# Performance work log

Hardware: AMD Instinct MI355X
Metric: run time of the kernel (lower is better)

The kernel has to match this reference:

```python
"""Conditioned hybrid decoder trunk: DEPTH pre-norm residual layers over all SEQ positions, all mixers causal.

Even layers: one adaLN-modulated RMSNorm, then ONE combined input projection whose columns are split between
  A) multi-head latent attention (low-rank q and kv compression, decoupled rotary key shared by all heads) and
  B) gated DeltaNet (short causal depthwise conv on q/k/v, L2-normed q/k, per-head decay, delta-rule state, chunked),
  head-group outputs concatenated into ONE output projection.
Odd layers: the same adaLN-modulated pre-norm, then
  C) gated linear attention (GLA) with a low-rank per-channel forget gate (chunked), its own output projection.
Every layer then runs an adaLN-modulated SwiGLU FFN. Each sub-layer: h = RMSNorm(x)*(1+scale)+shift, x += gate*f(h),
with (shift, scale, gate) = Linear(SiLU(c)). One final RMSNorm.

Inputs: x (BATCH, SEQ, D_MODEL) f32, c (BATCH, D_MODEL) f32, positions (BATCH, SEQ) int32, plus weights.
Output: (BATCH, SEQ, D_MODEL).
"""
import math
import jax, jax.numpy as jnp
from jax import lax
import numpy as np

D_MODEL = 2048
BATCH = 1
SEQ = 8192
DEPTH = 4

MLA_HEADS = 8
MLA_NOPE_DIM = 128
MLA_ROPE_DIM = 64
MLA_V_DIM = 128
MLA_QK_DIM = MLA_NOPE_DIM + MLA_ROPE_DIM
MLA_Q_RANK = 512
MLA_KV_RANK = 512
ROPE_THETA = 10000.0
ATTN_BLOCK = 128
GDN_HEADS = 8
GDN_HEAD_DIM = 128
GDN_DIM = GDN_HEADS * GDN_HEAD_DIM
GDN_CONV = 4
GDN_CHUNK = 64
GLA_HEADS = 4
GLA_KEY_DIM = D_MODEL // 2
GLA_VALUE_DIM = D_MODEL
GLA_HEAD_K = GLA_KEY_DIM // GLA_HEADS
GLA_HEAD_V = GLA_VALUE_DIM // GLA_HEADS
GLA_GATE_RANK = 16
GLA_GATE_NORMALIZER = 16.0
GLA_CHUNK = 64
D_FF = -(-8 * D_MODEL // (3 * 256)) * 256
MLA_IN = MLA_Q_RANK + MLA_KV_RANK + MLA_ROPE_DIM
GDN_IN = 4 * GDN_DIM + 2 * GDN_HEADS
EVEN_IN = MLA_IN + GDN_IN
EVEN_MIX = MLA_HEADS * MLA_V_DIM + GDN_DIM
GLA_IN = 2 * GLA_KEY_DIM + 2 * GLA_VALUE_DIM + GLA_GATE_RANK
N_EVEN = (DEPTH + 1) // 2
N_ODD = DEPTH // 2
EPS = 1e-6


def rms_norm(x, gain):
    xf = x.astype(jnp.float32)
    y = xf * lax.rsqrt(jnp.mean(xf * xf, axis=-1, keepdims=True) + EPS)
    return (y * gain.astype(jnp.float32)).astype(x.dtype)


def l2_norm(x):
    xf = x.astype(jnp.float32)
    return xf * lax.rsqrt(jnp.sum(xf * xf, axis=-1, keepdims=True) + EPS)


def split_cols(t, sizes):
    return jnp.split(t, np.cumsum(sizes)[:-1].tolist(), axis=-1)


def ada_modulation(c, w, b):
    m = (jax.nn.silu(c) @ w + b)[:, None, :]
    return jnp.split(m, 3, axis=-1)


def rope_tables(positions):
    half = MLA_ROPE_DIM // 2
    inv_freq = ROPE_THETA ** (-jnp.arange(half, dtype=jnp.float32) / half)
    ang = positions.astype(jnp.float32)[..., None] * inv_freq
    return jnp.cos(ang), jnp.sin(ang)


def apply_rope(x, cos, sin):
    x1, x2 = jnp.split(x.astype(jnp.float32), 2, axis=-1)
    return jnp.concatenate([x1 * cos - x2 * sin, x2 * cos + x1 * sin], axis=-1)


def causal_depthwise_conv(x, w):
    k_width, s = w.shape[0], x.shape[1]
    xp = jnp.pad(x, ((0, 0), (k_width - 1, 0), (0, 0)))
    y = xp[:, 0:s] * w[0]
    for j in range(1, k_width):
        y = y + xp[:, j:j + s] * w[j]
    return y


def causal_block_attention(q, k, v):
    b, h, s, dqk = q.shape
    nb = s // ATTN_BLOCK
    scale = 1.0 / math.sqrt(dqk)
    qb = jnp.moveaxis(q.reshape(b, h, nb, ATTN_BLOCK, dqk), 2, 0)
    kpos = jnp.arange(s)

    def one_block(args):
        q_blk, i = args
        qpos = i * ATTN_BLOCK + jnp.arange(ATTN_BLOCK)
        sc = jnp.einsum('bhqd,bhkd->bhqk', q_blk, k) * scale
        sc = jnp.where(kpos[None, :] <= qpos[:, None], sc, -jnp.inf)
        p = jax.nn.softmax(sc, axis=-1)
        return jnp.einsum('bhqk,bhkd->bhqd', p, v)

    o = lax.map(one_block, (qb, jnp.arange(nb)))
    return jnp.moveaxis(o, 0, 2).reshape(b, h, s, v.shape[-1])


def mla_branch(c_q, c_kv, k_rope, cos, sin, q_norm, w_uq, kv_norm, w_ukv):
    b, s, _ = c_q.shape
    q = (rms_norm(c_q, q_norm) @ w_uq).reshape(b, s, MLA_HEADS, MLA_QK_DIM)
    kv = (rms_norm(c_kv, kv_norm) @ w_ukv).reshape(b, s, MLA_HEADS, MLA_NOPE_DIM + MLA_V_DIM)
    q_nope, q_rope = q[..., :MLA_NOPE_DIM], q[..., MLA_NOPE_DIM:]
    k_nope, v = kv[..., :MLA_NOPE_DIM], kv[..., MLA_NOPE_DIM:]
    q_rope = apply_rope(q_rope, cos[:, :, None, :], sin[:, :, None, :])
    k_rope = apply_rope(k_rope, cos, sin)
    q = jnp.concatenate([q_nope.astype(jnp.float32), q_rope], axis=-1)
    k = jnp.concatenate([k_nope.astype(jnp.float32),
                         jnp.broadcast_to(k_rope[:, :, None, :], (b, s, MLA_HEADS, MLA_ROPE_DIM))], axis=-1)
    o = causal_block_attention(q.transpose(0, 2, 1, 3), k.transpose(0, 2, 1, 3),
                               v.astype(jnp.float32).transpose(0, 2, 1, 3))
    return o.transpose(0, 2, 1, 3).reshape(b, s, MLA_HEADS * MLA_V_DIM)


def gated_delta_rule_chunked(q, k, v, g, beta):
    b, h, s, dk = q.shape
    dv = v.shape[-1]
    cs, n = GDN_CHUNK, s // GDN_CHUNK
    q = q * (1.0 / math.sqrt(dk))
    q, k, v = (t.reshape(b, h, n, cs, t.shape[-1]) for t in (q, k, v))
    g, beta = g.reshape(b, h, n, cs), beta.reshape(b, h, n, cs)
    gc = jnp.cumsum(g, axis=-1)
    incl = jnp.tril(jnp.ones((cs, cs), dtype=bool))
    strict = jnp.tril(jnp.ones((cs, cs), dtype=bool), -1)
    decay = jnp.exp(jnp.where(incl, gc[..., :, None] - gc[..., None, :], -jnp.inf))
    k_beta = k * beta[..., None]
    lower = jnp.where(strict, jnp.einsum('bhnid,bhnjd->bhnij', k_beta, k) * decay, 0.0)
    t_mat = jnp.eye(cs, dtype=q.dtype) + lower
    rhs = jnp.concatenate([v * beta[..., None], k_beta * jnp.exp(gc)[..., None]], axis=-1)
    sol = lax.linalg.triangular_solve(t_mat, rhs, left_side=True, lower=True, unit_diagonal=True)
    u, w = sol[..., :dv], sol[..., dv:]
    intra = jnp.einsum('bhnid,bhnjd->bhnij', q, k) * decay
    g_last = gc[..., -1]
    k_dec = k * jnp.exp(g_last[..., None] - gc)[..., None]
    q_dec = q * jnp.exp(gc)[..., None]

    def step(state, inp):
        q_d, k_d, u_c, w_c, a_c, gl = inp
        v_new = u_c - jnp.einsum('bhcd,bhde->bhce', w_c, state)
        o = jnp.einsum('bhcd,bhde->bhce', q_d, state) + jnp.einsum('bhij,bhje->bhie', a_c, v_new)
        state = state * jnp.exp(gl)[..., None, None] + jnp.einsum('bhcd,bhce->bhde', k_d, v_new)
        return state, o

    xs = tuple(jnp.moveaxis(t, 2, 0) for t in (q_dec, k_dec, u, w, intra, g_last))
    _, o = lax.scan(step, jnp.zeros((b, h, dk, dv), q.dtype), xs)
    return jnp.moveaxis(o, 0, 2).reshape(b, h, s, dv)


def gdn_branch(qkv, z, b_logit, a_logit, conv_w, a_log, dt_bias, norm_g):
    bsz, s, _ = qkv.shape
    qkv = jax.nn.silu(causal_depthwise_conv(qkv, conv_w))
    q, k, v = jnp.split(qkv, 3, axis=-1)
    heads = lambda t: t.reshape(bsz, s, GDN_HEADS, GDN_HEAD_DIM)
    q, k = l2_norm(heads(q)), l2_norm(heads(k))
    v = heads(v).astype(jnp.float32)
    beta = jax.nn.sigmoid(b_logit.astype(jnp.float32))
    g = -jnp.exp(a_log.astype(jnp.float32)) * jax.nn.softplus(a_logit.astype(jnp.float32) + dt_bias)
    o = gated_delta_rule_chunked(q.transpose(0, 2, 1, 3), k.transpose(0, 2, 1, 3), v.transpose(0, 2, 1, 3),
                                 g.transpose(0, 2, 1), beta.transpose(0, 2, 1))
    o = rms_norm(o.transpose(0, 2, 1, 3), norm_g) * jax.nn.silu(heads(z).astype(jnp.float32))
    return o.reshape(bsz, s, GDN_DIM)


def ab_mixer(h, cos, sin, w_in, q_norm, w_uq, kv_norm, w_ukv, conv_w, a_log, dt_bias, gdn_norm, w_out):
    proj = h @ w_in
    c_q, c_kv, k_rope, qkv, z, b_logit, a_logit = split_cols(
        proj, [MLA_Q_RANK, MLA_KV_RANK, MLA_ROPE_DIM, 3 * GDN_DIM, GDN_DIM, GDN_HEADS, GDN_HEADS])
    o_a = mla_branch(c_q, c_kv, k_rope, cos, sin, q_norm, w_uq, kv_norm, w_ukv)
    o_b = gdn_branch(qkv, z, b_logit, a_logit, conv_w, a_log, dt_bias, gdn_norm)
    return jnp.concatenate([o_a, o_b], axis=-1).astype(h.dtype) @ w_out


def gla_chunked(q, k, v, gk):
    b, h, s, dk = q.shape
    dv = v.shape[-1]
    cs, n = GLA_CHUNK, s // GLA_CHUNK
    q = q * (1.0 / math.sqrt(dk))
    chunks = lambda t: jnp.moveaxis(t.reshape(b, h, n, cs, t.shape[-1]), 2, 0)
    bc = jnp.cumsum(gk.reshape(b, h, n, cs, dk), axis=3)
    causal = jnp.tril(jnp.ones((cs, cs), dtype=bool))[:, :, None]

    def step(state, inp):
        q_c, k_c, v_c, b_c = inp
        o_inter = jnp.einsum('bhcd,bhde->bhce', q_c * jnp.exp(b_c), state)
        rel = jnp.exp(jnp.where(causal, b_c[:, :, :, None, :] - b_c[:, :, None, :, :], -jnp.inf))
        scores = jnp.einsum('bhid,bhjd,bhijd->bhij', q_c, k_c, rel)
        o = o_inter + jnp.einsum('bhij,bhje->bhie', scores, v_c)
        b_last = b_c[:, :, -1:, :]
        state = state * jnp.exp(b_last[:, :, 0, :, None]) + jnp.einsum('bhcd,bhce->bhde', k_c * jnp.exp(b_last - b_c), v_c)
        return state, o

    _, o = lax.scan(step, jnp.zeros((b, h, dk, dv), q.dtype),
                    (chunks(q), chunks(k), chunks(v), jnp.moveaxis(bc, 2, 0)))
    return jnp.moveaxis(o, 0, 2).reshape(b, h, s, dv)


def gla_mixer(h, w_in, w_gk2, b_gk2, norm_g, w_out):
    bsz, s, _ = h.shape
    q, k, v, r, gk_low = split_cols(h @ w_in, [GLA_KEY_DIM, GLA_KEY_DIM, GLA_VALUE_DIM, GLA_VALUE_DIM, GLA_GATE_RANK])
    gk = jax.nn.log_sigmoid((gk_low @ w_gk2 + b_gk2).astype(jnp.float32)) / GLA_GATE_NORMALIZER
    hk = lambda t: t.astype(jnp.float32).reshape(bsz, s, GLA_HEADS, GLA_HEAD_K).transpose(0, 2, 1, 3)
    hv = lambda t: t.astype(jnp.float32).reshape(bsz, s, GLA_HEADS, GLA_HEAD_V).transpose(0, 2, 1, 3)
    o = gla_chunked(hk(q), hk(k), hv(v), hk(gk)).transpose(0, 2, 1, 3)
    o = rms_norm(o, norm_g) * jax.nn.silu(r.astype(jnp.float32).reshape(bsz, s, GLA_HEADS, GLA_HEAD_V))
    return o.reshape(bsz, s, GLA_VALUE_DIM).astype(h.dtype) @ w_out


def swiglu(h, w1, w3, w2):
    return (jax.nn.silu(h @ w1) * (h @ w3)) @ w2


def setup_inputs(seed: int = 0) -> dict:
    key = jax.random.key(seed)
    ks = iter(jax.random.split(key, 32))
    nrm = lambda shape, std: jax.random.normal(next(ks), shape, jnp.float32) * std
    gain = lambda shape: 1.0 + nrm(shape, 0.02)
    offset = jax.random.randint(next(ks), (BATCH, 1), 0, 1024, dtype=jnp.int32)
    positions = offset + jnp.arange(SEQ, dtype=jnp.int32)[None, :]
    a_log = jnp.log(jax.random.uniform(next(ks), (N_EVEN, GDN_HEADS), jnp.float32, 1.0, 16.0))
    dt = jnp.exp(jax.random.uniform(next(ks), (N_EVEN, GDN_HEADS), jnp.float32, math.log(1e-3), math.log(1e-1)))
    dt_bias = dt + jnp.log(-jnp.expm1(-dt))
    return {
        "x": nrm((BATCH, SEQ, D_MODEL), 1.0),
        "c": nrm((BATCH, D_MODEL), 1.0),
        "positions": positions,
        "norm_g": gain((DEPTH, 2, D_MODEL)),
        "ada_w": nrm((DEPTH, 2, D_MODEL, 3 * D_MODEL), 0.5 * D_MODEL ** -0.5),
        "ada_b": nrm((DEPTH, 2, 3 * D_MODEL), 0.01),
        "ab_w_in": nrm((N_EVEN, D_MODEL, EVEN_IN), D_MODEL ** -0.5),
        "mla_q_norm": gain((N_EVEN, MLA_Q_RANK)),
        "mla_w_uq": nrm((N_EVEN, MLA_Q_RANK, MLA_HEADS * MLA_QK_DIM), MLA_Q_RANK ** -0.5),
        "mla_kv_norm": gain((N_EVEN, MLA_KV_RANK)),
        "mla_w_ukv": nrm((N_EVEN, MLA_KV_RANK, MLA_HEADS * (MLA_NOPE_DIM + MLA_V_DIM)), MLA_KV_RANK ** -0.5),
        "gdn_conv_w": nrm((N_EVEN, GDN_CONV, 3 * GDN_DIM), GDN_CONV ** -0.5),
        "gdn_a_log": a_log,
        "gdn_dt_bias": dt_bias,
        "gdn_norm": gain((N_EVEN, GDN_HEAD_DIM)),
        "ab_w_out": nrm((N_EVEN, EVEN_MIX, D_MODEL), EVEN_MIX ** -0.5),
        "gla_w_in": nrm((N_ODD, D_MODEL, GLA_IN), D_MODEL ** -0.5),
        "gla_w_gk2": nrm((N_ODD, GLA_GATE_RANK, GLA_KEY_DIM), GLA_GATE_RANK ** -0.5),
        "gla_b_gk2": nrm((N_ODD, GLA_KEY_DIM), 0.01),
        "gla_norm": gain((N_ODD, GLA_HEAD_V)),
        "gla_w_out": nrm((N_ODD, GLA_VALUE_DIM, D_MODEL), GLA_VALUE_DIM ** -0.5),
        "ffn_w1": nrm((DEPTH, D_MODEL, D_FF), D_MODEL ** -0.5),
        "ffn_w3": nrm((DEPTH, D_MODEL, D_FF), D_MODEL ** -0.5),
        "ffn_w2": nrm((DEPTH, D_FF, D_MODEL), D_FF ** -0.5),
        "final_norm": gain((D_MODEL,)),
    }


def reference(x, c, positions, norm_g, ada_w, ada_b, ab_w_in, mla_q_norm, mla_w_uq, mla_kv_norm, mla_w_ukv,
              gdn_conv_w, gdn_a_log, gdn_dt_bias, gdn_norm, ab_w_out, gla_w_in, gla_w_gk2, gla_b_gk2, gla_norm,
              gla_w_out, ffn_w1, ffn_w3, ffn_w2, final_norm):
    cos, sin = rope_tables(positions)
    for layer in range(DEPTH):
        i = layer // 2
        shift, scale, gate = ada_modulation(c, ada_w[layer, 0], ada_b[layer, 0])
        h = rms_norm(x, norm_g[layer, 0]) * (1.0 + scale) + shift
        if layer % 2 == 0:
            mix = ab_mixer(h, cos, sin, ab_w_in[i], mla_q_norm[i], mla_w_uq[i], mla_kv_norm[i], mla_w_ukv[i],
                           gdn_conv_w[i], gdn_a_log[i], gdn_dt_bias[i], gdn_norm[i], ab_w_out[i])
        else:
            mix = gla_mixer(h, gla_w_in[i], gla_w_gk2[i], gla_b_gk2[i], gla_norm[i], gla_w_out[i])
        x = x + gate * mix
        shift, scale, gate = ada_modulation(c, ada_w[layer, 1], ada_b[layer, 1])
        h = rms_norm(x, norm_g[layer, 1]) * (1.0 + scale) + shift
        x = x + gate * swiglu(h, ffn_w1[layer], ffn_w3[layer], ffn_w2[layer])
    return rms_norm(x, final_norm)
```

## Files before the change

kernel.hip:

```cpp
#include <hip/hip_runtime.h>
#include <cstdio>
#include <cstdint>

namespace pg8 {
#define PG8_LAS __attribute__((address_space(3)))
typedef unsigned short bf16_t;
typedef short bf16x8 __attribute__((ext_vector_type(8)));
typedef float f32x4 __attribute__((ext_vector_type(4)));
typedef unsigned u32x4 __attribute__((ext_vector_type(4)));
constexpr int BM = 256, BK = 64, HALF = 128, HTB = HALF * BK * 2  , STAGE_BYTES = 8 * HTB, NXCD = 8, WGM = 8;

__host__ __device__ __forceinline__ int lds_byte(int r, int c) { const int st = (r >> 4) * 2 + (c >> 5), rr = r & 15, cc = c & 31, ob = rr * 64 + cc * 2; return st * 1024 + (ob ^ (((ob >> 9) & 1) << 5)); }
__host__ __device__ __forceinline__ void stage_rc(int b, int& R, int& C) { const int st = b / 1024, sb = b % 1024, swz = sb ^ (((sb >> 9) & 1) << 5); R = (st >> 1) * 16 + swz / 64; C = (st & 1) * 32 + (swz % 64) / 2; }
__host__ __device__ __forceinline__ int perm32(int rho) { const int n = rho >> 4, i = rho & 15; return 8 * (i >> 2) + 4 * n + (i & 3); }

struct Unit { int pm, pn; };
struct Gemm { const bf16_t* A; const bf16_t* Bt; int M, N, K; };

struct StaticOrder {
    int nM, nN, nwg, G, c;
    __host__ __device__ void init(int M, int N, int G_, int c_) { nM = M / BM; nN = N / BM; nwg = nM * nN; G = G_; c = c_; }
    __host__ __device__ bool next(int i, Unit& u) const {
        const long L = (long)i * G + c; if (L >= nwg) return false;
        int wgid = (int)L; { const int q = nwg / NXCD, r = nwg % NXCD, xcd = wgid % NXCD, off = wgid / NXCD; wgid = (xcd < r ? xcd * (q + 1) : r * (q + 1) + (xcd - r) * q) + off; }
        const int nig = WGM * nN, gid = wgid / nig, fm = gid * WGM, gsz = (nM - fm) < WGM ? (nM - fm) : WGM;
        u.pm = fm + ((wgid % nig) % gsz); u.pn = (wgid % nig) / gsz; return true;
    }
    __device__ __forceinline__ void a_ready(const Unit&) const {}
    __device__ __forceinline__ void done(const Unit&) const {}
};

__device__ __forceinline__ unsigned cvt_pk_bf16(float lo, float hi) { unsigned r; asm volatile("v_cvt_pk_bf16_f32 %0, %1, %2" : "=v"(r) : "v"(lo), "v"(hi)); return r; }
typedef float f32x2 __attribute__((ext_vector_type(2)));
__device__ __forceinline__ u32x4 pack8(const f32x4& a, const f32x4& b) { u32x4 w; w.x = cvt_pk_bf16(a[0], a[1]); w.y = cvt_pk_bf16(a[2], a[3]); w.z = cvt_pk_bf16(b[0], b[1]); w.w = cvt_pk_bf16(b[2], b[3]); return w; }
__device__ __forceinline__ float sumsq4(const f32x4& a) { return (a[0] * a[0] + a[1] * a[1]) + (a[2] * a[2] + a[3] * a[3]); }
__device__ __forceinline__ void rope8(f32x4& v0, f32x4& v1, const f32x4& c4, const f32x4& s4) {
    const f32x4 a = v0, b = v1;
    v0[0] = a[0] * c4[0] - a[1] * s4[0]; v0[1] = a[1] * c4[0] + a[0] * s4[0];
    v0[2] = a[2] * c4[1] - a[3] * s4[1]; v0[3] = a[3] * c4[1] + a[2] * s4[1];
    v1[0] = b[0] * c4[2] - b[1] * s4[2]; v1[1] = b[1] * c4[2] + b[0] * s4[2];
    v1[2] = b[2] * c4[3] - b[3] * s4[3]; v1[3] = b[3] * c4[3] + b[2] * s4[3];
}
constexpr int TOK = 8192;
struct EpiEvenIn {
    static constexpr bool PERM = true, AFTER_DRAIN = false;
    bf16_t *CQ, *CKV, *QKV, *Z, *KH; float *SSQ, *BA; const float *cosT, *sinT;
    __device__ __forceinline__ void operator()(const f32x4 (&acc)[2][2][4][2], const Unit& u, int wr, int wc, int fr_in, int fq_in) const {
        int fr = fr_in, fq = fq_in; asm volatile("" : "+v"(fr), "+v"(fq));
        const int row0 = u.pm * BM + wr * 64 + fr;
        if (u.pn < 20) {
            bf16_t* base; int ldc, colt;
            if (u.pn < 2) { base = CQ; ldc = 512; colt = u.pn * 256; } else if (u.pn < 4) { base = CKV; ldc = 512; colt = (u.pn - 2) * 256; }
            else if (u.pn < 16) { base = QKV; ldc = 3072; colt = (u.pn - 4) * 256; } else { base = Z; ldc = 1024; colt = (u.pn - 16) * 256; }
            const int col0 = colt + wc * 32 + 8 * fq;
#pragma unroll
            for (int ai = 0; ai < 2; ++ai)
#pragma unroll
                for (int m = 0; m < 4; ++m) { const int row = row0 + ai * HALF + m * 16; bf16_t* rowp = base + (size_t)row * ldc + col0; float ss = 0.f;
#pragma unroll
                    for (int bj = 0; bj < 2; ++bj) { const f32x4 v0 = acc[ai][bj][m][0], v1 = acc[ai][bj][m][1]; ss += sumsq4(v0) + sumsq4(v1); *(u32x4*)(rowp + bj * HALF) = pack8(v0, v1); }
                    if (u.pn < 4) { const int ln = fq * 16 + fr; ss += __builtin_bit_cast(float, __builtin_amdgcn_ds_bpermute((ln ^ 16) << 2, __builtin_bit_cast(int, ss))); ss += __builtin_bit_cast(float, __builtin_amdgcn_ds_bpermute((ln ^ 32) << 2, __builtin_bit_cast(int, ss))); if (fq == 0) SSQ[(size_t)row * 16 + u.pn * 4 + wc] = ss; } }
        } else {
            if (wc < 2) {
#pragma unroll
                for (int ai = 0; ai < 2; ++ai)
#pragma unroll
                    for (int m = 0; m < 4; ++m) { const int row = row0 + ai * HALF + m * 16; f32x4 v0 = acc[ai][0][m][0], v1 = acc[ai][0][m][1];
                        const int i0 = 16 * wc + 4 * fq; const f32x4 c4 = *(const f32x4*)(cosT + (size_t)row * 32 + i0), s4 = *(const f32x4*)(sinT + (size_t)row * 32 + i0);
                        rope8(v0, v1, c4, s4); const u32x4 w = pack8(v0, v1);
#pragma unroll
                        for (int h = 0; h < 8; ++h) *(u32x4*)(KH + ((size_t)h * TOK + row) * 192 + 128 + 32 * wc + 8 * fq) = w; }
            } else if (wc == 2) {
                if (fq < 2) {
#pragma unroll
                    for (int ai = 0; ai < 2; ++ai)
#pragma unroll
                        for (int m = 0; m < 4; ++m) { const int row = row0 + ai * HALF + m * 16; float* p = BA + (size_t)row * 16 + 8 * fq; *(f32x4*)p = acc[ai][0][m][0]; *(f32x4*)(p + 4) = acc[ai][0][m][1]; }
                }
            }
        }
    }
};
struct EpiUq {
    static constexpr bool PERM = true, AFTER_DRAIN = false;
    bf16_t* QH; const float* SSQ; const float *cosT, *sinT; float qscale;
    __device__ __forceinline__ void operator()(const f32x4 (&acc)[2][2][4][2], const Unit& u, int wr, int wc, int fr_in, int fq_in) const {
        int fr = fr_in, fq = fq_in; asm volatile("" : "+v"(fr), "+v"(fq));
        const int row0 = u.pm * BM + wr * 64 + fr;
#pragma unroll
        for (int ai = 0; ai < 2; ++ai)
#pragma unroll
            for (int m = 0; m < 4; ++m) { const int row = row0 + ai * HALF + m * 16;
                const f32x4 p0 = *(const f32x4*)(SSQ + (size_t)row * 16), p1 = *(const f32x4*)(SSQ + (size_t)row * 16 + 4);
                const float ssum = ((p0[0] + p0[1]) + (p0[2] + p0[3])) + ((p1[0] + p1[1]) + (p1[2] + p1[3]));
                const float rq = rsqrtf(ssum * (1.0f / 512.0f) + 1e-6f) * qscale;
#pragma unroll
                for (int bj = 0; bj < 2; ++bj) { const int c8 = u.pn * BM + bj * HALF + wc * 32 + 8 * fq; const int head = c8 / 192, d = c8 - head * 192;
                    f32x4 v0 = acc[ai][bj][m][0] * rq, v1 = acc[ai][bj][m][1] * rq;
                    if (d >= 128) { const int i0 = (d - 128) >> 1; const f32x4 c4 = *(const f32x4*)(cosT + (size_t)row * 32 + i0), s4 = *(const f32x4*)(sinT + (size_t)row * 32 + i0); rope8(v0, v1, c4, s4); }
                    *(u32x4*)(QH + ((size_t)head * TOK + row) * 192 + d) = pack8(v0, v1); } }
    }
};
struct EpiUkv {
    static constexpr bool PERM = true, AFTER_DRAIN = false;
    bf16_t *KH, *VT; const float* SSQ;
    __device__ __forceinline__ void operator()(const f32x4 (&acc)[2][2][4][2], const Unit& u, int wr, int wc, int fr_in, int fq_in) const {
        int fr = fr_in, fq = fq_in; asm volatile("" : "+v"(fr), "+v"(fq));
        const int row0 = u.pm * BM + wr * 64 + fr, head = u.pn;
#pragma unroll
        for (int ai = 0; ai < 2; ++ai)
#pragma unroll
            for (int m = 0; m < 4; ++m) { const int row = row0 + ai * HALF + m * 16;
                const f32x4 p0 = *(const f32x4*)(SSQ + (size_t)row * 16 + 8), p1 = *(const f32x4*)(SSQ + (size_t)row * 16 + 12);
                const float ssum = ((p0[0] + p0[1]) + (p0[2] + p0[3])) + ((p1[0] + p1[1]) + (p1[2] + p1[3]));
                const float rk = rsqrtf(ssum * (1.0f / 512.0f) + 1e-6f);
                { const f32x4 v0 = acc[ai][0][m][0] * rk, v1 = acc[ai][0][m][1] * rk; *(u32x4*)(KH + ((size_t)head * TOK + row) * 192 + wc * 32 + 8 * fq) = pack8(v0, v1); }
                { const f32x4 v0 = acc[ai][1][m][0] * rk, v1 = acc[ai][1][m][1] * rk; const u32x4 w = pack8(v0, v1); bf16_t* vp = VT + ((size_t)head * 128 + wc * 32 + 8 * fq) * TOK + row;
                  vp[0 * TOK] = (bf16_t)(w.x & 0xffffu); vp[1 * TOK] = (bf16_t)(w.x >> 16); vp[2 * TOK] = (bf16_t)(w.y & 0xffffu); vp[3 * TOK] = (bf16_t)(w.y >> 16);
                  vp[4 * TOK] = (bf16_t)(w.z & 0xffffu); vp[5 * TOK] = (bf16_t)(w.z >> 16); vp[6 * TOK] = (bf16_t)(w.w & 0xffffu); vp[7 * TOK] = (bf16_t)(w.w >> 16); } }
    }
};
struct EpiOddIn {
    static constexpr bool PERM = true, AFTER_DRAIN = false;
    bf16_t *Q, *K, *V, *R;
    __device__ __forceinline__ void operator()(const f32x4 (&acc)[2][2][4][2], const Unit& u, int wr, int wc, int fr_in, int fq_in) const {
        int fr = fr_in, fq = fq_in; asm volatile("" : "+v"(fr), "+v"(fq));
        const int row0 = u.pm * BM + wr * 64 + fr;
        bf16_t* base; int ldc, colt;
        if (u.pn < 4) { base = Q; ldc = 1024; colt = u.pn * 256; } else if (u.pn < 8) { base = K; ldc = 1024; colt = (u.pn - 4) * 256; }
        else if (u.pn < 16) { base = V; ldc = 2048; colt = (u.pn - 8) * 256; } else { base = R; ldc = 2048; colt = (u.pn - 16) * 256; }
        const int col0 = colt + wc * 32 + 8 * fq;
#pragma unroll
        for (int ai = 0; ai < 2; ++ai)
#pragma unroll
            for (int m = 0; m < 4; ++m) { bf16_t* rowp = base + (size_t)(row0 + ai * HALF + m * 16) * ldc + col0;
#pragma unroll
                for (int bj = 0; bj < 2; ++bj) *(u32x4*)(rowp + bj * HALF) = pack8(acc[ai][bj][m][0], acc[ai][bj][m][1]); }
    }
};
struct EpiResid {
    static constexpr bool PERM = false, AFTER_DRAIN = false;
    const float* xin; float* xout; const float* gate;
    __device__ __forceinline__ void operator()(const f32x4 (&acc)[2][2][4][2], const Unit& u, int wr, int wc, int fr_in, int fq_in) const {
        int fr = fr_in, fq = fq_in; asm volatile("" : "+v"(fr), "+v"(fq));
        const int row0 = u.pm * BM + wr * 64 + fr, col0 = u.pn * BM + wc * 32 + 4 * fq;
        f32x4 gv[2][2];
#pragma unroll
        for (int bj = 0; bj < 2; ++bj)
#pragma unroll
            for (int n = 0; n < 2; ++n) gv[bj][n] = *(const f32x4*)(gate + col0 + bj * HALF + n * 16);
#pragma unroll
        for (int ai = 0; ai < 2; ++ai)
#pragma unroll
            for (int m = 0; m < 4; ++m) { const size_t off = (size_t)(row0 + ai * HALF + m * 16) * 2048 + col0;
#pragma unroll
                for (int bj = 0; bj < 2; ++bj)
#pragma unroll
                    for (int n = 0; n < 2; ++n) { const f32x4 x = *(const f32x4*)(xin + off + bj * HALF + n * 16); *(f32x4*)(xout + off + bj * HALF + n * 16) = x + gv[bj][n] * acc[ai][bj][m][n]; } }
    }
};
struct EpiFfnUp {
    static constexpr bool PERM = true, AFTER_DRAIN = false;
    bf16_t* HID;
    __device__ __forceinline__ void operator()(const f32x4 (&acc)[2][2][4][2], const Unit& u, int wr, int wc, int fr_in, int fq_in) const {
        int fr = fr_in, fq = fq_in; asm volatile("" : "+v"(fr), "+v"(fq));
        const int row0 = u.pm * BM + wr * 64 + fr, colh = u.pn * 128 + wc * 32 + 8 * fq;
#pragma unroll
        for (int ai = 0; ai < 2; ++ai)
#pragma unroll
            for (int m = 0; m < 4; ++m) { f32x4 h4[2];
#pragma unroll
                for (int bj = 0; bj < 2; ++bj) { const f32x4 a = acc[ai][bj][m][0], b = acc[ai][bj][m][1];
#pragma unroll
                    for (int j = 0; j < 4; ++j) h4[bj][j] = a[j] * __builtin_amdgcn_rcpf(1.0f + __builtin_amdgcn_exp2f(-1.4426950408889634f * a[j])) * b[j]; }
                *(u32x4*)(HID + (size_t)(row0 + ai * HALF + m * 16) * 5632 + colh) = pack8(h4[0], h4[1]); }
    }
};
template <class Epi, class Sched, bool ALIGN_EPI = false, bool SP2 = false>
__device__ __forceinline__ void gemm_phase(PG8_LAS unsigned char* lds, const Gemm g, const Sched& S, const Epi& E) {
    int tid_l = threadIdx.x; asm volatile("" : "+v"(tid_l));
    const int tid = tid_l, wid = __builtin_amdgcn_readfirstlane(tid >> 6), lane = tid & 63, wr = wid >> 2, wc = wid & 3, fr = lane & 15, fq = lane >> 4;
    const int K = g.K, nt = K / BK;
    unsigned voffA[2], voffB[2];
#pragma unroll
    for (int i = 0; i < 2; ++i) { int R, C; stage_rc(tid * 16 + i * 8192, R, C); const int Rb = Epi::PERM ? ((R & ~31) + perm32(R & 31)) : R;
        voffA[i] = (unsigned)(R * K + C) * 2u; voffB[i] = (unsigned)(Rb * K + C) * 2u; }
    const size_t kstep = (size_t)(BK * 2);
    const size_t hstep = (size_t)HALF * K * 2;
    const size_t tstep = 2 * hstep;
    const unsigned ldsw = (unsigned)wid * 1024u;
    const int aoff = lds_byte(wr * 64 + fr, fq * 8), boff = lds_byte(wc * 32 + fr, fq * 8);
#define PG8_SA(b, h) (((b) * 2 + (h)) * HTB)
#define PG8_SB(b, h) ((4 + (b) * 2 + (h)) * HTB)
#define PG8_STAGE(bufoff, gbase, voff) do { _Pragma("unroll") for (int _i = 0; _i < 2; ++_i) \
        __builtin_amdgcn_global_load_lds((const unsigned*)((const char*)(gbase) + (voff)[_i]), (PG8_LAS unsigned*)(lds + (bufoff) + ldsw + _i * 8192), 16, 0, 0); } while (0)
#define PG8_LDA(dst, b, h) do { _Pragma("unroll") for (int m = 0; m < 4; ++m) _Pragma("unroll") for (int k = 0; k < 2; ++k) dst[m][k] = *(const PG8_LAS bf16x8*)(lds + PG8_SA(b, h) + aoff + m * 2048 + k * 1024); } while (0)
#define PG8_LDB(dst, b, h) do { _Pragma("unroll") for (int n = 0; n < 2; ++n) _Pragma("unroll") for (int k = 0; k < 2; ++k) dst[n][k] = *(const PG8_LAS bf16x8*)(lds + PG8_SB(b, h) + boff + n * 2048 + k * 1024); } while (0)
#define PG8_MMA(ai, bj, At, Bt) do { __builtin_amdgcn_s_setprio(1); _Pragma("unroll") for (int m = 0; m < 4; ++m) _Pragma("unroll") for (int n = 0; n < 2; ++n) _Pragma("unroll") for (int k = 0; k < 2; ++k) \
        acc[ai][bj][m][n] = __builtin_amdgcn_mfma_f32_16x16x32_bf16(Bt[n][k], At[m][k], acc[ai][bj][m][n], 0, 0, 0); __builtin_amdgcn_s_setprio(0); } while (0)
#define PG8_WAIT_V(n) asm volatile("s_waitcnt vmcnt(" #n ")" ::: "memory")
#define PG8_WAIT_L(n) asm volatile("s_waitcnt lgkmcnt(" #n ")" ::: "memory")
#define PG8_BAR __builtin_amdgcn_s_barrier()
#define PG8_SCHED __builtin_amdgcn_sched_barrier(0)
    Unit cur, nxt; int ui = 0;
    if (!S.next(0, cur)) return;
    f32x4 acc[2][2][4][2];
#pragma unroll
    for (int a = 0; a < 2; ++a)
#pragma unroll
        for (int b = 0; b < 2; ++b)
#pragma unroll
            for (int m = 0; m < 4; ++m)
#pragma unroll
                for (int n = 0; n < 2; ++n) acc[a][b][m][n] = (f32x4){0.f, 0.f, 0.f, 0.f};
    bf16x8 At[4][2], B0[2][2], B1[2][2];
    const char* cA = (const char*)g.A + (size_t)cur.pm * tstep; const char* cB = (const char*)g.Bt + (size_t)cur.pn * tstep;
    S.a_ready(cur);
    if constexpr (SP2) {
        PG8_STAGE(PG8_SB(0, 0), cB, voffB); PG8_STAGE(PG8_SB(0, 1), cB + hstep, voffB); PG8_STAGE(PG8_SA(0, 0), cA, voffA); PG8_STAGE(PG8_SA(0, 1), cA + hstep, voffA);
        if (wr == 1) PG8_BAR;
        PG8_WAIT_V(2); PG8_BAR;
        PG8_STAGE(PG8_SB(1, 0), cB + kstep, voffB); PG8_STAGE(PG8_SA(1, 0), cA + kstep, voffA); PG8_STAGE(PG8_SB(1, 1), cB + hstep + kstep, voffB);
        PG8_WAIT_V(6); PG8_BAR;
    } else {
        PG8_STAGE(PG8_SB(0, 0), cB, voffB); PG8_STAGE(PG8_SA(0, 0), cA, voffA); PG8_STAGE(PG8_SB(0, 1), cB + hstep, voffB); PG8_STAGE(PG8_SA(0, 1), cA + hstep, voffA);
        if (wr == 1) PG8_BAR;
        PG8_WAIT_V(4); PG8_BAR;
        PG8_STAGE(PG8_SB(1, 0), cB + kstep, voffB); PG8_STAGE(PG8_SA(1, 0), cA + kstep, voffA); PG8_STAGE(PG8_SB(1, 1), cB + hstep + kstep, voffB);
        PG8_WAIT_V(6); PG8_BAR;
    }
    for (;;) {
        const bool has_next = S.next(ui + 1, nxt);
        const char* nA = has_next ? (const char*)g.A + (size_t)nxt.pm * tstep : cA; const char* nB = has_next ? (const char*)g.Bt + (size_t)nxt.pn * tstep : cB;
        for (int t = 0; t < nt; t += 2) {
            const bool last = (t == nt - 2);
            const char* a1 = cA + (size_t)(t + 1) * kstep;
            const char* a2 = last ? nA : cA + (size_t)(t + 2) * kstep; const char* b2 = last ? nB : cB + (size_t)(t + 2) * kstep;
            const char* a3 = a2 + kstep; const char* b3 = b2 + kstep;
            if (last && has_next) S.a_ready(nxt);
            if constexpr (SP2) {
            PG8_LDB(B0, 0, 0); PG8_LDB(B1, 0, 1); PG8_SCHED; PG8_LDA(At, 0, 0); PG8_STAGE(PG8_SA(1, 1), a1 + hstep, voffA);
            PG8_WAIT_V(8); PG8_WAIT_L(0); PG8_BAR; PG8_MMA(0, 0, At, B0); PG8_MMA(0, 1, At, B1); PG8_BAR; PG8_SCHED;
            PG8_LDA(At, 0, 1); PG8_STAGE(PG8_SB(0, 0), b2, voffB); PG8_STAGE(PG8_SB(0, 1), b2 + hstep, voffB); PG8_STAGE(PG8_SA(0, 0), a2, voffA);
            PG8_WAIT_V(8); PG8_WAIT_L(0); PG8_BAR; PG8_MMA(1, 0, At, B0); PG8_MMA(1, 1, At, B1); PG8_BAR; PG8_SCHED;
            PG8_LDB(B0, 1, 0); PG8_LDB(B1, 1, 1); PG8_SCHED; PG8_LDA(At, 1, 0); PG8_STAGE(PG8_SA(0, 1), a2 + hstep, voffA);
            PG8_WAIT_V(8); PG8_WAIT_L(0); PG8_BAR; PG8_MMA(0, 0, At, B0); PG8_MMA(0, 1, At, B1); PG8_BAR; PG8_SCHED;
            PG8_LDA(At, 1, 1); PG8_STAGE(PG8_SB(1, 0), b3, voffB); PG8_STAGE(PG8_SB(1, 1), b3 + hstep, voffB); PG8_STAGE(PG8_SA(1, 0), a3, voffA);
            PG8_WAIT_V(8); PG8_WAIT_L(0); PG8_BAR; PG8_MMA(1, 0, At, B0); PG8_MMA(1, 1, At, B1); PG8_BAR; PG8_SCHED;
            } else {
            PG8_LDB(B0, 0, 0); PG8_SCHED; PG8_LDA(At, 0, 0); PG8_STAGE(PG8_SA(1, 1), a1 + hstep, voffA);
            PG8_WAIT_L(8); PG8_BAR; PG8_WAIT_L(0); PG8_MMA(0, 0, At, B0); PG8_BAR; PG8_SCHED;
            PG8_LDB(B1, 0, 1); PG8_STAGE(PG8_SB(0, 0), b2, voffB);
            PG8_BAR; PG8_WAIT_L(0); PG8_MMA(0, 1, At, B1); PG8_BAR;
            PG8_LDA(At, 0, 1); PG8_STAGE(PG8_SA(0, 0), a2, voffA);
            PG8_BAR; PG8_WAIT_L(0); PG8_MMA(1, 0, At, B0); PG8_BAR; PG8_SCHED;
            PG8_STAGE(PG8_SB(0, 1), b2 + hstep, voffB);
            PG8_WAIT_V(6); PG8_BAR; PG8_MMA(1, 1, At, B1); PG8_BAR;
            PG8_LDB(B0, 1, 0); PG8_SCHED; PG8_LDA(At, 1, 0); PG8_STAGE(PG8_SA(0, 1), a2 + hstep, voffA);
            PG8_WAIT_L(8); PG8_BAR; PG8_WAIT_L(0); PG8_MMA(0, 0, At, B0); PG8_BAR; PG8_SCHED;
            PG8_LDB(B1, 1, 1); PG8_STAGE(PG8_SB(1, 0), b3, voffB);
            PG8_BAR; PG8_WAIT_L(0); PG8_MMA(0, 1, At, B1); PG8_BAR;
            PG8_LDA(At, 1, 1); PG8_STAGE(PG8_SA(1, 0), a3, voffA);
            PG8_BAR; PG8_WAIT_L(0); PG8_MMA(1, 0, At, B0); PG8_BAR; PG8_SCHED;
            PG8_STAGE(PG8_SB(1, 1), b3 + hstep, voffB);
            PG8_WAIT_V(6); PG8_BAR; PG8_MMA(1, 1, At, B1); PG8_BAR;
            }
        }
        if constexpr (ALIGN_EPI) { if (wr == 0) PG8_BAR; }
        if constexpr (!Epi::AFTER_DRAIN) { E(acc, cur, wr, wc, fr, fq); S.done(cur); }
        if (!has_next) break;
#pragma unroll
        for (int a = 0; a < 2; ++a)
#pragma unroll
            for (int b = 0; b < 2; ++b)
#pragma unroll
                for (int m = 0; m < 4; ++m)
#pragma unroll
                    for (int n = 0; n < 2; ++n) acc[a][b][m][n] = (f32x4){0.f, 0.f, 0.f, 0.f};
        cur = nxt; cA = nA; cB = nB; ++ui;
        if constexpr (ALIGN_EPI) { if (wr == 1) PG8_BAR; }
    }
    PG8_WAIT_V(0);
    if constexpr (!ALIGN_EPI) { if (wr == 0) PG8_BAR; }
    PG8_BAR;
    if constexpr (Epi::AFTER_DRAIN) { E.fused(acc, cur, wr, wc, fr, fq, lds, wid, lane); S.done(cur); }
#undef PG8_SA
#undef PG8_SB
#undef PG8_STAGE
#undef PG8_LDA
#undef PG8_LDB
#undef PG8_MMA
#undef PG8_WAIT_V
#undef PG8_WAIT_L
#undef PG8_BAR
#undef PG8_SCHED
}
}
#define GAS __attribute__((address_space(1)))
#define LAS __attribute__((address_space(3)))
typedef unsigned short bf16;
typedef unsigned v4u __attribute__((ext_vector_type(4)));
typedef unsigned v2u __attribute__((ext_vector_type(2)));
typedef float f32x4 __attribute__((ext_vector_type(4)));
typedef short bf16x8 __attribute__((ext_vector_type(8)));
typedef GAS unsigned gu32;
#define RLX_AGENT __ATOMIC_RELAXED, __HIP_MEMORY_SCOPE_AGENT
#define LDS_WAIT() asm volatile("s_waitcnt lgkmcnt(0)" ::: "memory")
#define VM_WAIT() asm volatile("s_waitcnt vmcnt(0)" ::: "memory")

constexpr int NWAVES = 8;
constexpr int TOK = 8192, DM = 2048, DFF = 5632, NLAYER = 4;
constexpr int EIN_SRC = 5200, EIN_NP = 5376, OIN_SRC = 6160, OIN_NP = 6144;
constexpr float EPS = 1e-6f;
constexpr size_t MiB = 1u << 20;
constexpr size_t WS_CTL = 0, CTL_ZERO_BYTES = 1 * MiB;
constexpr size_t WS_MODP = 1 * MiB;
constexpr size_t WS_MODS = 3 * MiB;
constexpr size_t WS_COS = 4 * MiB, WS_SIN = 5 * MiB;
constexpr size_t WS_SSQ = 6 * MiB;
constexpr size_t WS_BA = 6 * MiB + 512 * 1024;
constexpr size_t WS_WGL = 7 * MiB;
constexpr size_t WS_WEIN = 8 * MiB;
constexpr size_t WS_WUQ = WS_WEIN + 42 * MiB;
constexpr size_t WS_WUKV = WS_WUQ + 3 * MiB;
constexpr size_t WS_WEOUT = WS_WUKV + 4 * MiB;
constexpr size_t WS_WOIN = WS_WEOUT + 16 * MiB;
constexpr size_t WS_WOOUT = WS_WOIN + 48 * MiB;
constexpr size_t WS_W13 = WS_WOOUT + 16 * MiB;
constexpr size_t WS_W2 = WS_W13 + 176 * MiB;
constexpr size_t WS_H = WS_W2 + 88 * MiB;
constexpr size_t WS_PROJ = WS_H + 32 * MiB;
constexpr size_t WS_QH = WS_PROJ + 96 * MiB;
constexpr size_t WS_KH = WS_QH + 24 * MiB;
constexpr size_t WS_VT = WS_KH + 24 * MiB;
constexpr size_t WS_MIX = WS_VT + 16 * MiB;
constexpr size_t WS_HID = WS_MIX + 32 * MiB;
constexpr size_t WS_OG = WS_HID + 88 * MiB;
constexpr size_t WS_SCR = WS_OG + 64 * MiB;
constexpr size_t WS_END = WS_SCR + 256 * MiB;
constexpr int CW_BAR = 4096;
constexpr int RING_BYTES = 131072, LDSCTL_OFF = RING_BYTES, LDS_BYTES = 147456, MISC_OFF = LDS_BYTES - 256;

__device__ __forceinline__ unsigned f2bf(float f) { unsigned u = __builtin_bit_cast(unsigned, f); return (u + 0x7fffu + ((u >> 16) & 1u)) >> 16; }
__device__ __forceinline__ unsigned pk2(float lo, float hi) { return f2bf(lo) | (f2bf(hi) << 16); }
__device__ __forceinline__ float bf2f(unsigned b) { return __builtin_bit_cast(float, (b & 0xffffu) << 16); }
__device__ __forceinline__ float bflo(unsigned w) { return __builtin_bit_cast(float, w << 16); }
__device__ __forceinline__ float bfhi(unsigned w) { return __builtin_bit_cast(float, w & 0xffff0000u); }
__device__ __forceinline__ float shx(float v, int k, int lane) { return __builtin_bit_cast(float, __builtin_amdgcn_ds_bpermute((lane ^ k) << 2, __builtin_bit_cast(int, v))); }
__device__ __forceinline__ float wave_sum(float v, int lane) {
#pragma unroll
    for (int o = 1; o < 64; o <<= 1) v += shx(v, o, lane);
    return v;
}
__device__ __forceinline__ float wave_max(float v, int lane) {
#pragma unroll
    for (int o = 1; o < 64; o <<= 1) v = fmaxf(v, shx(v, o, lane));
    return v;
}
__device__ __forceinline__ float silu_f(float a) { return a / (1.0f + __expf(-a)); }
__device__ __forceinline__ float softplus_f(float x) { return x > 20.f ? x : log1pf(__expf(x)); }

__host__ __device__ __forceinline__ int map_ein(int c) { if (c < 1024) return c; if (c < 1088) { const int i = c - 1024; return 5120 + (i < 32 ? 2 * i : 2 * (i - 32) + 1); } if (c < 5184) return c - 64; return c; }
__host__ __device__ __forceinline__ int map_uq(int c) { const int h = c / 192, d = c - h * 192; if (d < 128) return c; const int i = d - 128; return h * 192 + 128 + (i < 32 ? 2 * i : 2 * (i - 32) + 1); }
__host__ __device__ __forceinline__ int map_w13(int hc, int n) { const int pn = hc >> 7, rem = hc & 127, wc = rem >> 5, fq = (rem >> 3) & 3, bj = (rem >> 2) & 1, j = rem & 3; return 256 * pn + 128 * bj + 32 * wc + 8 * fq + 4 * n + j; }
enum { K_PLAIN = 0, K_EIN = 1, K_UQ = 2, K_W1 = 3, K_W3 = 4, K_OIN = 5 };

struct Args { const void* in[25]; float* out; unsigned char* ws; int ph_lo, ph_hi; };
struct Frame {
    LAS unsigned char* lds; unsigned char* ldsg; volatile LAS unsigned* MISC; gu32* ctl; unsigned char* ws;
    int wave, G, gw, NGW;
};
__device__ __forceinline__ int opaque_tid() { int t = threadIdx.x; asm volatile("" : "+v"(t)); return t; }
struct WDesc { const float* W; int ld, ncols, K; const float* kscale; int kind; bf16* D0; bf16* D1; int nitems; };

__device__ __forceinline__ WDesc get_wdesc(const Args& a, int mi) {
    WDesc d; d.kscale = nullptr; d.D1 = nullptr; d.kind = K_PLAIN;
    unsigned char* ws = a.ws;
    if (mi < 8) { const int i = mi >> 2, w = mi & 3;
        if (w == 0) { d.W = (const float*)a.in[6] + (size_t)i * DM * EIN_SRC; d.ld = EIN_SRC; d.ncols = EIN_SRC; d.K = DM; d.kind = K_EIN; d.D0 = (bf16*)(ws + WS_WEIN) + (size_t)i * EIN_NP * DM; }
        else if (w == 1) { d.W = (const float*)a.in[8] + (size_t)i * 512 * 1536; d.ld = 1536; d.ncols = 1536; d.K = 512; d.kind = K_UQ; d.kscale = (const float*)a.in[7] + i * 512; d.D0 = (bf16*)(ws + WS_WUQ) + (size_t)i * 1536 * 512; }
        else if (w == 2) { d.W = (const float*)a.in[10] + (size_t)i * 512 * 2048; d.ld = 2048; d.ncols = 2048; d.K = 512; d.kscale = (const float*)a.in[9] + i * 512; d.D0 = (bf16*)(ws + WS_WUKV) + (size_t)i * 2048 * 512; }
        else { d.W = (const float*)a.in[15] + (size_t)i * DM * DM; d.ld = DM; d.ncols = DM; d.K = DM; d.D0 = (bf16*)(ws + WS_WEOUT) + (size_t)i * DM * DM; }
    } else if (mi < 12) { const int i = (mi - 8) >> 1, w = (mi - 8) & 1;
        if (w == 0) { d.W = (const float*)a.in[16] + (size_t)i * DM * OIN_SRC; d.ld = OIN_SRC; d.ncols = OIN_SRC; d.K = DM; d.kind = K_OIN; d.D0 = (bf16*)(ws + WS_WOIN) + (size_t)i * OIN_NP * DM; d.D1 = (bf16*)(ws + WS_WGL) + (size_t)i * 16 * DM; }
        else { d.W = (const float*)a.in[20] + (size_t)i * DM * DM; d.ld = DM; d.ncols = DM; d.K = DM; d.D0 = (bf16*)(ws + WS_WOOUT) + (size_t)i * DM * DM; }
    } else { const int l = (mi - 12) / 3, w = (mi - 12) - 3 * l;
        if (w == 0) { d.W = (const float*)a.in[21] + (size_t)l * DM * DFF; d.ld = DFF; d.ncols = DFF; d.K = DM; d.kind = K_W1; d.D0 = (bf16*)(ws + WS_W13) + (size_t)l * 2 * DFF * DM; }
        else if (w == 1) { d.W = (const float*)a.in[22] + (size_t)l * DM * DFF; d.ld = DFF; d.ncols = DFF; d.K = DM; d.kind = K_W3; d.D0 = (bf16*)(ws + WS_W13) + (size_t)l * 2 * DFF * DM; }
        else { d.W = (const float*)a.in[23] + (size_t)l * DFF * DM; d.ld = DM; d.ncols = DM; d.K = DFF; d.D0 = (bf16*)(ws + WS_W2) + (size_t)l * DM * DFF; }
    }
    d.nitems = ((d.ncols + 63) / 64) * (d.K / 64);
    return d;
}
__device__ __forceinline__ bf16* wrow_ptr(const WDesc& d, int col) {
    int r = col;
    if (d.kind == K_EIN) r = map_ein(col); else if (d.kind == K_UQ) r = map_uq(col); else if (d.kind == K_W1) r = map_w13(col, 0); else if (d.kind == K_W3) r = map_w13(col, 1);
    else if (d.kind == K_OIN) { if (col >= OIN_NP) return d.D1 + (size_t)(col - OIN_NP) * d.K; }
    return d.D0 + (size_t)r * d.K;
}
__device__ __forceinline__ void p0_item(const WDesc& d, LAS float* scr, int item, int lane) {
    const int ncb = (d.ncols + 63) / 64, kb = item / ncb, cb = item - kb * ncb, k0 = 64 * kb, c0 = 64 * cb;
    const int cc = c0 + lane; const bool cv = cc < d.ncols;
    const float* src = d.W + (size_t)k0 * d.ld + cc;
    float v[64];
#pragma unroll
    for (int i = 0; i < 64; ++i) v[i] = cv ? src[(size_t)i * d.ld] : 0.f;
    if (d.kscale) {
#pragma unroll
        for (int i = 0; i < 64; ++i) v[i] *= d.kscale[k0 + i]; }
#pragma unroll
    for (int i = 0; i < 64; ++i) scr[i * 65 + lane] = v[i];
    LDS_WAIT(); asm volatile("" ::: "memory");
    const int c = lane & 7;
#pragma unroll
    for (int j = 0; j < 8; ++j) { const int n = (lane >> 3) + 8 * j; const int col = c0 + n;
        if (col < d.ncols) { const LAS float* s = scr + (8 * c) * 65 + n;
            v4u o; o.x = pk2(s[0 * 65], s[1 * 65]); o.y = pk2(s[2 * 65], s[3 * 65]); o.z = pk2(s[4 * 65], s[5 * 65]); o.w = pk2(s[6 * 65], s[7 * 65]);
            *(GAS v4u*)(wrow_ptr(d, col) + k0 + 8 * c) = o; } }
    LDS_WAIT(); asm volatile("" ::: "memory");
}
constexpr int ADA_TASKS = 8 * 24 * 8;
__device__ __forceinline__ void p0_prologue(Frame& F, const Args& a) {
    LAS float* scr = (LAS float*)(F.lds + F.wave * 16640);
    const int tid = opaque_tid(), lane = tid & 63;
    int g = F.gw;
    for (; g < ADA_TASKS; g += F.NGW) {
        const int m = g / 192, rem = g - m * 192, cg = rem >> 3, ks = rem & 7;
        const float* W = (const float*)a.in[4] + (size_t)m * DM * 6144 + (size_t)(ks * 256) * 6144 + cg * 256 + 4 * lane;
        const float* cvec = (const float*)a.in[1] + ks * 256;
        f32x4 acc = {0.f, 0.f, 0.f, 0.f};
#pragma unroll 8
        for (int k = 0; k < 256; ++k) { const float cv = cvec[k]; const float sc = cv / (1.0f + __expf(-cv)); const f32x4 w = *(const f32x4*)(W + (size_t)k * 6144); acc += w * sc; }
        *(f32x4*)((float*)(a.ws + WS_MODP) + ((size_t)(m * 8 + ks)) * 6144 + cg * 256 + 4 * lane) = acc;
    }
    g -= ADA_TASKS;
    { int mi = 0, mstart = 0; WDesc d = get_wdesc(a, 0);
      for (;;) { while (mi < 24 && g >= mstart + d.nitems) { mstart += d.nitems; ++mi; if (mi < 24) d = get_wdesc(a, mi); }
          if (mi >= 24) break; p0_item(d, scr, g - mstart, lane); g += F.NGW; } }
    { const size_t per = (size_t)(EIN_NP - EIN_SRC) * DM / 8;
      for (size_t i = (size_t)blockIdx.x * 512 + tid; i < 2 * per; i += (size_t)F.G * 512) { const size_t l = i / per, r = i - l * per;
          *(v4u*)((bf16*)(a.ws + WS_WEIN) + l * EIN_NP * DM + (size_t)EIN_SRC * DM + r * 8) = (v4u){0u, 0u, 0u, 0u}; } }
    { const int* pos = (const int*)a.in[2]; float* ct = (float*)(a.ws + WS_COS); float* st = (float*)(a.ws + WS_SIN);
      for (int i = blockIdx.x * 512 + tid; i < TOK * 32; i += F.G * 512) { const int t = i >> 5, j = i & 31;
          const float inv = powf(10000.0f, -(float)j / 32.0f); const float ang = (float)pos[t] * inv; ct[i] = cosf(ang); st[i] = sinf(ang); } }
}
template <int MODE> __device__ __forceinline__ void norm_phase(Frame& F, const Args& a, const float* xin, const float* g, int modidx, bf16* H, float* outf) {
    float* gs = (float*)F.ldsg; float* sh = gs + 2048;
    const int tid_l = opaque_tid(), lane_l = tid_l & 63;
    for (int c = tid_l; c < 2048; c += 512) {
        const float gv = g[c];
        if (MODE == 0) { const float* bp = (const float*)a.in[5] + (size_t)modidx * 6144; const float* pp = (const float*)(a.ws + WS_MODP) + (size_t)modidx * 8 * 6144;
            float shf = bp[c], scl = bp[2048 + c], gt = bp[4096 + c];
#pragma unroll
            for (int ks = 0; ks < 8; ++ks) { shf += pp[ks * 6144 + c]; scl += pp[ks * 6144 + 2048 + c]; gt += pp[ks * 6144 + 4096 + c]; }
            gs[c] = gv * (1.0f + scl); sh[c] = shf;
            if (blockIdx.x == 0) ((float*)(a.ws + WS_MODS))[modidx * 2048 + c] = gt;
        } else { gs[c] = gv; sh[c] = 0.f; }
    }
    __syncthreads();
    int gw_l = F.gw; asm volatile("" : "+s"(gw_l));
    for (int m = gw_l; m < TOK; m += F.NGW) {
        const f32x4* xr = (const f32x4*)(xin + (size_t)m * DM) + lane_l;
        f32x4 v[8]; float s = 0.f;
#pragma unroll
        for (int j = 0; j < 8; ++j) { v[j] = xr[64 * j]; s += (v[j][0] * v[j][0] + v[j][1] * v[j][1]) + (v[j][2] * v[j][2] + v[j][3] * v[j][3]); }
        const float r = rsqrtf(wave_sum(s, lane_l) * (1.0f / DM) + EPS);
#pragma unroll
        for (int j = 0; j < 8; ++j) { const int col = 4 * lane_l + 256 * j; const f32x4 gg = *(const f32x4*)(gs + col), ss = *(const f32x4*)(sh + col);
            const f32x4 o = v[j] * r * gg + ss;
            if (MODE == 0) { v2u w; w.x = pk2(o[0], o[1]); w.y = pk2(o[2], o[3]); *(v2u*)(H + (size_t)m * DM + col) = w; }
            else *(f32x4*)(outf + (size_t)m * DM + col) = o; }
    }
    __syncthreads();
}
template <int HD> __device__ __forceinline__ void gatenorm_phase(Frame& F, const float* OG, int ogld, const float* gnorm, const bf16* gatein, int gld, bf16* MIX, int mixoff) {
    constexpr int NC = (HD == 128) ? 1024 : 2048, PER = NC / 64, LPH = HD / PER;
    const int lane_l = opaque_tid() & 63; int gw_l = F.gw; asm volatile("" : "+s"(gw_l));
    for (int m = gw_l; m < TOK; m += F.NGW) {
        const float* orow = OG + (size_t)m * ogld + PER * lane_l; float v[PER]; float s = 0.f;
#pragma unroll
        for (int j = 0; j < PER; j += 4) { const f32x4 t = *(const f32x4*)(orow + j); v[j] = t[0]; v[j + 1] = t[1]; v[j + 2] = t[2]; v[j + 3] = t[3]; s += (t[0] * t[0] + t[1] * t[1]) + (t[2] * t[2] + t[3] * t[3]); }
#pragma unroll
        for (int o = 1; o < LPH; o <<= 1) s += shx(s, o, lane_l);
        const float r = rsqrtf(s * (1.0f / HD) + EPS);
        const int cbase = PER * lane_l, hc = cbase % HD;
        const bf16* zr = gatein + (size_t)m * gld + cbase; bf16* out = MIX + (size_t)m * DM + mixoff + cbase;
#pragma unroll
        for (int j = 0; j < PER; j += 8) { const v4u zz = *(const v4u*)(zr + j); float z[8] = {bflo(zz.x), bfhi(zz.x), bflo(zz.y), bfhi(zz.y), bflo(zz.z), bfhi(zz.z), bflo(zz.w), bfhi(zz.w)}; float o8[8];
#pragma unroll
            for (int e = 0; e < 8; ++e) o8[e] = v[j + e] * r * gnorm[hc + j + e] * silu_f(z[e]);
            v4u w; w.x = pk2(o8[0], o8[1]); w.y = pk2(o8[2], o8[3]); w.z = pk2(o8[4], o8[5]); w.w = pk2(o8[6], o8[7]); *(v4u*)(out + j) = w; }
    }
}
#define XB_TMO      128
#define XB_XCNT(j)  (256  + 64 * (j))
#define XB_XSUB(j)  (1280 + 64 * (j))
#define XB_XGEN(j)  (2304 + 64 * (j))
#define XB_TOP      3328
#define XB_TOPGEN   3392
#define XCD_BAR_WORDS 3456
#define XB_SPIN_CAP (1u << 18)

__device__ __forceinline__ unsigned xb_ld(unsigned* p)              { return __hip_atomic_load(p, __ATOMIC_RELAXED, __HIP_MEMORY_SCOPE_AGENT); }
__device__ __forceinline__ unsigned xb_add(unsigned* p, unsigned v) { return __hip_atomic_fetch_add(p, v, __ATOMIC_RELAXED, __HIP_MEMORY_SCOPE_AGENT); }
__device__ __forceinline__ unsigned xb_xcc_id() { return (unsigned)__builtin_amdgcn_s_getreg((3 << 11) | 20) & 0xFu; }
#define XB_SPIN(cond, bar) do { unsigned _sp = 0; while (cond) { __builtin_amdgcn_s_sleep(1); \
    if ((++_sp & 255u) == 0u) { if (xb_ld(&(bar)[XB_TMO])) break; if (_sp > XB_SPIN_CAP) { atomicAdd(&(bar)[XB_TMO], 1u); break; } } } } while (0)

struct XcdBarrier {
    unsigned* bar; unsigned x;
    volatile LAS unsigned* st;
};

__device__ __forceinline__ XcdBarrier xcd_barrier_post(unsigned* bar, volatile LAS unsigned* st) {
    XcdBarrier b; b.bar = bar; b.x = xb_xcc_id(); b.st = st;
    if (threadIdx.x == 0) (void)xb_add(&bar[XB_XCNT(b.x)], 1u);
    return b;
}
__device__ __forceinline__ void xcd_barrier_complete(unsigned* bar, unsigned x, unsigned& nloc, unsigned& nx) {
    const unsigned G = gridDim.x * gridDim.y * gridDim.z;
    unsigned sum, cnt, mine, sp = 0u;
    for (;;) {
        sum = 0u; cnt = 0u; mine = 0u;
#pragma unroll
        for (unsigned j = 0; j < 16; ++j) { const unsigned c = xb_ld(&bar[XB_XCNT(j)]); sum += c; cnt += (c > 0u) ? 1u : 0u; mine = (j == x) ? c : mine; }
        if (sum == G) break;
        __builtin_amdgcn_s_sleep(1);
        if ((++sp & 255u) == 0u) { if (xb_ld(&bar[XB_TMO])) break; if (sp > XB_SPIN_CAP) { atomicAdd(&bar[XB_TMO], 1u); break; } }
    }
    nloc = mine > 0u ? mine : 1u; nx = cnt > 0u ? cnt : 1u;
}

__device__ __forceinline__ void xcd_barrier(const XcdBarrier& b) {
    asm volatile("s_waitcnt vmcnt(0)" ::: "memory");
    __syncthreads();
    if (threadIdx.x == 0) {
        unsigned* bar = b.bar;
        __builtin_amdgcn_s_waitcnt(0);
        unsigned nloc = b.st[0], nx = b.st[1];
        if (nloc == 0u) { xcd_barrier_complete(bar, b.x, nloc, nx); b.st[0] = nloc; b.st[1] = nx; }
        const unsigned old = xb_add(&bar[XB_XSUB(b.x)], 1u);
        const unsigned gen = old / nloc;
        if (old + 1u == (gen + 1u) * nloc) {
            __builtin_amdgcn_fence(__ATOMIC_RELEASE, "agent");
            asm volatile("s_waitcnt vmcnt(0)" ::: "memory");
            const unsigned og = xb_add(&bar[XB_TOP], 1u);
            const unsigned tg = og / nx;
            if (og + 1u == (tg + 1u) * nx) xb_add(&bar[XB_TOPGEN], 1u);
            else XB_SPIN(xb_ld(&bar[XB_TOPGEN]) == tg, bar);
            __builtin_amdgcn_fence(__ATOMIC_ACQUIRE, "agent");
            xb_add(&bar[XB_XGEN(b.x)], 1u);
            asm volatile("s_waitcnt vmcnt(0)" ::: "memory");
        } else {
            XB_SPIN(xb_ld(&bar[XB_XGEN(b.x)]) == gen, bar);
            __builtin_amdgcn_fence(__ATOMIC_ACQUIRE, "agent");
            asm volatile("s_waitcnt vmcnt(0)" ::: "memory");
        }
    }
    __syncthreads();
}
typedef float f32x16 __attribute__((ext_vector_type(16)));
constexpr int AT_TILES_HEAD = 2112, AT_TILES = 8 * AT_TILES_HEAD;
constexpr int AT_KSTR = 400, AT_VSTR = 136;
constexpr int AT_KBYTES = 64 * AT_KSTR, AT_VBYTES = 128 * AT_VSTR, AT_BUF = AT_KBYTES + AT_VBYTES;
constexpr size_t AT_OPART_BYTES = (size_t)256 * 3 * 256 * 128 * 4;
constexpr int AT_NSLOW = 128, AT_WSLOW = 19, AT_WFAST = 25;
__device__ __forceinline__ int at_start(int c, int nb) { const long cw = (c < AT_NSLOW) ? (long)AT_WSLOW * c : (long)AT_WSLOW * AT_NSLOW + (long)AT_WFAST * (c - AT_NSLOW);
    const long W = (long)AT_WSLOW * AT_NSLOW + (long)AT_WFAST * (nb - AT_NSLOW); return (int)((cw * AT_TILES) / W); }
__device__ __forceinline__ void at_decode(int s, int& h, int& i, int& j) {
    h = s / AT_TILES_HEAD; const int r = s - h * AT_TILES_HEAD;
    int ii = (int)((sqrtf(1.0f + 2.0f * (float)r) - 1.0f) * 0.5f);
    if (ii < 0) ii = 0; if (ii > 31) ii = 31;
    while (ii < 31 && 2 * (ii + 1) * (ii + 2) <= r) ++ii;
    while (ii > 0 && 2 * ii * (ii + 1) > r) --ii;
    i = ii; j = r - 2 * ii * (ii + 1);
}
__device__ __forceinline__ int at_owner(int s, int nb) {
    int lo = 0, hi = nb - 1;
    while (lo < hi) { const int mid = (lo + hi + 1) >> 1; if (at_start(mid, nb) <= s) lo = mid; else hi = mid - 1; }
    return lo;
}
__device__ __forceinline__ float fexp2(float x) { return __builtin_amdgcn_exp2f(x); }
__device__ __forceinline__ unsigned cvtpk(float lo, float hi) { unsigned r; asm volatile("v_cvt_pk_bf16_f32 %0, %1, %2" : "=v"(r) : "v"(lo), "v"(hi)); return r; }

__device__ __forceinline__ void attn_phase(Frame& F, const bf16* QH, const bf16* KH, const bf16* VT, bf16* MIX, float* OPART, float* ML, int vcu, int b0) {
    const int nb = F.G - b0, c = vcu - b0;
    if (c < 0) return;
    const int tid = opaque_tid(), lane = tid & 63, w = F.wave, r = lane & 31, hh = lane >> 5;
    LAS unsigned char* lds = F.lds;
    const int kkey = tid >> 3, kc8 = tid & 7, vdv = tid >> 2, vc4 = tid & 3;
    const unsigned lK = (unsigned)(kkey * AT_KSTR + kc8 * 16), lV = (unsigned)(AT_KBYTES + vdv * AT_VSTR + vc4 * 16);
    const unsigned aK = (unsigned)(r * AT_KSTR + hh * 16), aV = (unsigned)(AT_KBYTES + r * AT_VSTR + hh * 8);
    int cur = at_start(c, nb); const int end = at_start(c + 1, nb);
    while (cur < end) {
        int h, i, j0; at_decode(cur, h, i, j0);
        const int n_i = 4 * (i + 1), j1 = (j0 + (end - cur) < n_i) ? j0 + (end - cur) : n_i, base = cur - j0;
        const bool whole = (j0 == 0) && (j1 == n_i);
        const int part = c - at_owner(base, nb);
        cur += j1 - j0;
        const int qrow = 256 * i + 32 * w + r;
        bf16x8 qf[12];
        { const bf16* qp = QH + ((size_t)h * TOK + qrow) * 192 + 8 * hh;
#pragma unroll
          for (int s = 0; s < 12; ++s) qf[s] = *(const bf16x8*)(qp + 16 * s); }
        f32x16 o[4];
#pragma unroll
        for (int d = 0; d < 4; ++d)
#pragma unroll
            for (int e = 0; e < 16; ++e) o[d][e] = 0.f;
        float m = -1e30f, l = 0.f;
        const bf16* gK = KH + ((size_t)h * TOK + kkey) * 192 + 8 * kc8;
        const bf16* gV = VT + ((size_t)h * 128 + vdv) * TOK + 8 * vc4;
        v4u kreg[3], vreg[2];
#define AT_LOAD(j) do { const bf16* pk_ = gK + (size_t)(j) * (64 * 192); const bf16* pv_ = gV + (size_t)(j) * 64; \
        kreg[0] = *(const v4u*)(pk_); kreg[1] = *(const v4u*)(pk_ + 64); kreg[2] = *(const v4u*)(pk_ + 128); vreg[0] = *(const v4u*)(pv_); vreg[1] = *(const v4u*)(pv_ + 32); } while (0)
#define AT_STORE(buf) do { LAS unsigned char* b_ = lds + (buf) * AT_BUF; \
        *(LAS v4u*)(b_ + lK) = kreg[0]; *(LAS v4u*)(b_ + lK + 128) = kreg[1]; *(LAS v4u*)(b_ + lK + 256) = kreg[2]; \
        *(LAS v2u*)(b_ + lV) = (v2u){vreg[0].x, vreg[0].y}; *(LAS v2u*)(b_ + lV + 8) = (v2u){vreg[0].z, vreg[0].w}; \
        *(LAS v2u*)(b_ + lV + 64) = (v2u){vreg[1].x, vreg[1].y}; *(LAS v2u*)(b_ + lV + 72) = (v2u){vreg[1].z, vreg[1].w}; } while (0)
        __syncthreads();
        AT_LOAD(j0); AT_STORE(0);
        __syncthreads();
        int cb = 0;
        for (int j = j0; j < j1; ++j) {
            if (j + 1 < j1) AT_LOAD(j + 1);
            const bool diag = (j >= 4 * i);
            if (!(diag && 64 * j > 256 * i + 32 * w + 31)) {
                LAS unsigned char* kb = lds + cb * AT_BUF;
                f32x16 s0, s1;
#pragma unroll
                for (int e = 0; e < 16; ++e) { s0[e] = 0.f; s1[e] = 0.f; }
#pragma unroll
                for (int s = 0; s < 12; ++s) {
                    const bf16x8 a0 = *(const LAS bf16x8*)(kb + aK + s * 32), a1 = *(const LAS bf16x8*)(kb + aK + 32 * AT_KSTR + s * 32);
                    s0 = __builtin_amdgcn_mfma_f32_32x32x16_bf16(a0, qf[s], s0, 0, 0, 0);
                    s1 = __builtin_amdgcn_mfma_f32_32x32x16_bf16(a1, qf[s], s1, 0, 0, 0);
                }
                if (diag) {
                    const int kq = 64 * j + 4 * hh - qrow;
#pragma unroll
                    for (int e = 0; e < 16; ++e) { const int ko = (e & 3) + 8 * (e >> 2);
                        if (kq + ko > 0) s0[e] = -INFINITY; if (kq + ko + 32 > 0) s1[e] = -INFINITY; }
                }
                float mx = fmaxf(s0[0], s1[0]);
#pragma unroll
                for (int e = 1; e < 16; ++e) mx = fmaxf(mx, fmaxf(s0[e], s1[e]));
                mx = fmaxf(mx, shx(mx, 32, lane));
                const float mn = fmaxf(m, mx), alpha = fexp2(m - mn); m = mn;
                float ps = 0.f;
#pragma unroll
                for (int e = 0; e < 16; ++e) { s0[e] = fexp2(s0[e] - mn); s1[e] = fexp2(s1[e] - mn); ps += s0[e] + s1[e]; }
                l = l * alpha + ps;
#pragma unroll
                for (int d = 0; d < 4; ++d)
#pragma unroll
                    for (int e = 0; e < 16; ++e) o[d][e] *= alpha;
                bf16x8 pf[4];
                { v4u t;
                  t.x = cvtpk(s0[0], s0[1]); t.y = cvtpk(s0[2], s0[3]); t.z = cvtpk(s0[4], s0[5]); t.w = cvtpk(s0[6], s0[7]); pf[0] = __builtin_bit_cast(bf16x8, t);
                  t.x = cvtpk(s0[8], s0[9]); t.y = cvtpk(s0[10], s0[11]); t.z = cvtpk(s0[12], s0[13]); t.w = cvtpk(s0[14], s0[15]); pf[1] = __builtin_bit_cast(bf16x8, t);
                  t.x = cvtpk(s1[0], s1[1]); t.y = cvtpk(s1[2], s1[3]); t.z = cvtpk(s1[4], s1[5]); t.w = cvtpk(s1[6], s1[7]); pf[2] = __builtin_bit_cast(bf16x8, t);
                  t.x = cvtpk(s1[8], s1[9]); t.y = cvtpk(s1[10], s1[11]); t.z = cvtpk(s1[12], s1[13]); t.w = cvtpk(s1[14], s1[15]); pf[3] = __builtin_bit_cast(bf16x8, t); }
#pragma unroll
                for (int d = 0; d < 4; ++d)
#pragma unroll
                    for (int ks = 0; ks < 4; ++ks) {
                        const v2u lo = *(const LAS v2u*)(kb + aV + d * 32 * AT_VSTR + ks * 32), hi = *(const LAS v2u*)(kb + aV + d * 32 * AT_VSTR + ks * 32 + 16);
                        const v4u av = {lo.x, lo.y, hi.x, hi.y};
                        o[d] = __builtin_amdgcn_mfma_f32_32x32x16_bf16(__builtin_bit_cast(bf16x8, av), pf[ks], o[d], 0, 0, 0);
                    }
            }
            if (j + 1 < j1) AT_STORE(cb ^ 1);
            __syncthreads();
            cb ^= 1;
        }
#undef AT_LOAD
#undef AT_STORE
        const float lt = l + shx(l, 32, lane);
        if (whole) {
            const float inv = 1.0f / lt;
            bf16* op = MIX + (size_t)qrow * DM + h * 128 + 4 * hh;
#pragma unroll
            for (int d = 0; d < 4; ++d)
#pragma unroll
                for (int g4 = 0; g4 < 4; ++g4) { v2u wv; wv.x = pk2(o[d][4 * g4] * inv, o[d][4 * g4 + 1] * inv); wv.y = pk2(o[d][4 * g4 + 2] * inv, o[d][4 * g4 + 3] * inv);
                    *(v2u*)(op + 32 * d + 8 * g4) = wv; }
        } else {
            const size_t slot = (size_t)(h * 32 + i) * 3 + part;
            float* op = OPART + (slot * 256 + 32 * w + r) * 128 + 4 * hh;
#pragma unroll
            for (int d = 0; d < 4; ++d)
#pragma unroll
                for (int g4 = 0; g4 < 4; ++g4) *(f32x4*)(op + 32 * d + 8 * g4) = (f32x4){o[d][4 * g4], o[d][4 * g4 + 1], o[d][4 * g4 + 2], o[d][4 * g4 + 3]};
            if (hh == 0) { float* mp = ML + (slot * 256 + 32 * w + r) * 2; mp[0] = m; mp[1] = lt; }
        }
    }
    __syncthreads();
}
__device__ __forceinline__ void attn_merge_phase(Frame& F, const float* OPART, const float* ML, bf16* MIX, int b0) {
    const int nb = F.G - b0, lane = opaque_tid() & 63;
    int gw_l = F.gw; asm volatile("" : "+s"(gw_l));
    for (int task = gw_l; task < 256 * 256; task += F.NGW) {
        const int b = task >> 8, row = task & 255, h = b >> 5, i = b & 31;
        const int base = h * AT_TILES_HEAD + 2 * i * (i + 1), n_i = 4 * (i + 1);
        const int clo = at_owner(base, nb), chi = at_owner(base + n_i - 1, nb), np = chi - clo + 1;
        if (np <= 1) continue;
        float mk[3], lk[3]; float M = -1e30f;
#pragma unroll
        for (int k = 0; k < 3; ++k) { mk[k] = -1e30f; lk[k] = 0.f; if (k < np) { const float* mp = ML + (((size_t)b * 3 + k) * 256 + row) * 2; mk[k] = mp[0]; lk[k] = mp[1]; } M = fmaxf(M, mk[k]); }
        float L = 0.f, o0 = 0.f, o1 = 0.f;
#pragma unroll
        for (int k = 0; k < 3; ++k) if (k < np) { const float wk = fexp2(mk[k] - M); L += wk * lk[k]; const float* op = OPART + (((size_t)b * 3 + k) * 256 + row) * 128 + 2 * lane; o0 += wk * op[0]; o1 += wk * op[1]; }
        const float inv = 1.0f / L;
        *(unsigned*)(MIX + (size_t)(256 * i + row) * DM + h * 128 + 2 * lane) = pk2(o0 * inv, o1 * inv);
    }
}
constexpr int GD_WP = 0, GD_QD = 16384, GD_AI = 32768, GD_KDT = 40960, GD_U = 57344, GD_EGL = 90112, GD_UNIT = 90368;
constexpr size_t GD_OPS_BYTES = (size_t)1024 * GD_UNIT;
__host__ __device__ __forceinline__ int perm_pos(int o) { return (o < 16) ? 8 * (o >> 2) + (o & 3) : 8 * ((o - 16) >> 2) + 4 + (o & 3); }
constexpr int GP_XF = 0, GP_KF = 32768, GP_VF = 65536, GP_QB = 98304, GP_KB = 115712, GP_G = 133120;
constexpr int GP_BSTR = 272, GP_LSTR = 68;
typedef float f32x4v __attribute__((ext_vector_type(4)));

__device__ __forceinline__ void gdn_prep_phase(Frame& F, const bf16* QKV, const float* BA, const float* convw, const float* a_log, const float* dt_bias, unsigned char* OPS) {
    const int tid = opaque_tid(), lane = tid & 63, w = F.wave;
    LAS unsigned char* lds = F.lds;
    LAS float* XF = (LAS float*)(lds + GP_XF); LAS float* KF = (LAS float*)(lds + GP_KF); LAS float* VF = (LAS float*)(lds + GP_VF);
    LAS float* LM = (LAS float*)(lds + GP_XF);
    LAS float* gbeta = (LAS float*)(lds + GP_G); LAS float* ggc = gbeta + 64; LAS float* gegc = gbeta + 128;
    for (int unit = blockIdx.x; unit < 1024; unit += F.G) {
        const int h = unit & 7, n = unit >> 3, t0 = 64 * n;
        unsigned char* ops = OPS + (size_t)(h * 128 + n) * GD_UNIT;
        if (tid < 384) {
            const int seg = tid >> 7, rh = (tid >> 6) & 1, cp = tid & 63, ch = seg * 1024 + h * 128 + 2 * cp;
            float w0[4], w1[4];
#pragma unroll
            for (int j = 0; j < 4; ++j) { w0[j] = convw[j * 3072 + ch]; w1[j] = convw[j * 3072 + ch + 1]; }
            float a0[3], a1[3];
#pragma unroll
            for (int j = 0; j < 3; ++j) { const int tt = t0 + 32 * rh - 3 + j; unsigned v = 0u; if (tt >= 0) v = *(const unsigned*)(QKV + (size_t)tt * 3072 + ch); a0[j] = bflo(v); a1[j] = bfhi(v); }
            LAS float* dst = (seg == 0 ? XF : seg == 1 ? KF : VF) + 2 * cp;
#pragma unroll 4
            for (int t = 0; t < 32; ++t) { const int tt = t0 + 32 * rh + t; const unsigned v = *(const unsigned*)(QKV + (size_t)tt * 3072 + ch); const float c0 = bflo(v), c1 = bfhi(v);
                const float y0 = w0[0] * a0[0] + w0[1] * a0[1] + w0[2] * a0[2] + w0[3] * c0, y1 = w1[0] * a1[0] + w1[1] * a1[1] + w1[2] * a1[2] + w1[3] * c1;
                a0[0] = a0[1]; a0[1] = a0[2]; a0[2] = c0; a1[0] = a1[1]; a1[1] = a1[2]; a1[2] = c1;
                dst[(32 * rh + t) * 128] = silu_f(y0); dst[(32 * rh + t) * 128 + 1] = silu_f(y1); }
        }
        __syncthreads();
        for (int rr = 0; rr < 16; ++rr) { const int row = w * 16 + rr;
            const bool isk = row >= 64; const int t = row & 63; LAS float* src = (isk ? KF : XF) + t * 128 + 2 * lane;
            const float v0 = src[0], v1 = src[1]; const float rn = rsqrtf(wave_sum(v0 * v0 + v1 * v1, lane) + EPS);
            if (isk) { src[0] = v0 * rn; src[1] = v1 * rn; *(LAS unsigned*)(lds + GP_KB + t * GP_BSTR + 4 * lane) = pk2(v0 * rn, v1 * rn); }
            else *(LAS unsigned*)(lds + GP_QB + t * GP_BSTR + 4 * lane) = pk2(v0 * rn * 0.08838834764831845f, v1 * rn * 0.08838834764831845f); }
        if (w == 0) {
            const float beta = 1.0f / (1.0f + __expf(-BA[(size_t)(t0 + lane) * 16 + h]));
            const float g = -__expf(a_log[h]) * softplus_f(BA[(size_t)(t0 + lane) * 16 + 8 + h] + dt_bias[h]);
            float gc = g;
#pragma unroll
            for (int d = 1; d < 64; d <<= 1) { const float up = __builtin_bit_cast(float, __builtin_amdgcn_ds_bpermute(((lane - d) & 63) << 2, __builtin_bit_cast(int, gc))); if (lane >= d) gc += up; }
            gbeta[lane] = beta; ggc[lane] = gc; gegc[lane] = __expf(gc); gbeta[192 + lane] = beta * __expf(gc);
        }
        __syncthreads();
        {   const int fr = lane & 15, fg = lane >> 4;
#pragma unroll 1
            for (int tt = 0; tt < 4; ++tt) { const int task = w * 4 + tt, isA = task >> 4, mi = (task >> 2) & 3, nj = task & 3;
                if (mi >= nj) {
                    f32x4v acc = {0.f, 0.f, 0.f, 0.f};
                    const LAS unsigned char* ab = lds + (isA ? GP_QB : GP_KB) + (16 * mi + fr) * GP_BSTR + 16 * fg; const LAS unsigned char* bb = lds + GP_KB + (16 * nj + fr) * GP_BSTR + 16 * fg;
#pragma unroll
                    for (int s = 0; s < 4; ++s) acc = __builtin_amdgcn_mfma_f32_16x16x32_bf16(*(const LAS bf16x8*)(ab + 64 * s), *(const LAS bf16x8*)(bb + 64 * s), acc, 0, 0, 0);
                    const int j = 16 * nj + fr; const float gj = ggc[j];
#pragma unroll
                    for (int e = 0; e < 4; ++e) { const int i = 16 * mi + 4 * fg + e; const float dec = __expf(ggc[i] - gj);
                        if (isA) { const float v = (i >= j) ? acc[e] * dec : 0.f; *(bf16*)(ops + GD_AI + i * 128 + ((j & 32) + perm_pos(j & 31)) * 2) = (bf16)f2bf(v); }
                        else { LM[i * GP_LSTR + j] = (i > j) ? acc[e] * dec * gbeta[i] : 0.f; } }
                } else if (isA) {
                    const int j = 16 * nj + fr;
#pragma unroll
                    for (int e = 0; e < 4; ++e) { const int i = 16 * mi + 4 * fg + e; *(bf16*)(ops + GD_AI + i * 128 + ((j & 32) + perm_pos(j & 31)) * 2) = (bf16)0; }
                }
            }
        }
        __syncthreads();
        if (tid < 256) {
            const int c = tid, isw = c >> 7, cc = c & 127;
            const LAS float* bsrc = (isw ? KF : VF) + cc; const LAS float* facp = gbeta + (isw ? 192 : 0);
            float x[64];
#pragma unroll
            for (int i = 0; i < 64; ++i) x[i] = 0.f;
#pragma unroll
            for (int i = 0; i < 64; ++i) {
                float acc = bsrc[i * 128] * facp[i];
#pragma unroll
                for (int j4 = 0; j4 < 16; ++j4) if (4 * j4 < i) { const f32x4v l4 = *(const LAS f32x4v*)(LM + i * GP_LSTR + 4 * j4);
                    acc -= l4[0] * x[4 * j4]; acc -= l4[1] * x[4 * j4 + 1]; acc -= l4[2] * x[4 * j4 + 2]; acc -= l4[3] * x[4 * j4 + 3]; }
                x[i] = acc;
                __builtin_amdgcn_sched_barrier(0);
            }
            if (isw) {
                bf16* wp = (bf16*)(ops + GD_WP) + (cc & 96) + perm_pos(cc & 31);
#pragma unroll
                for (int i = 0; i < 64; ++i) wp[i * 128] = (bf16)f2bf(x[i]);
            } else {
                float* up = (float*)(ops + GD_U) + (size_t)(cc >> 4) * 1024 + (cc & 15) * 4;
#pragma unroll
                for (int i = 0; i < 64; ++i) up[(i >> 4) * 256 + ((i & 15) >> 2) * 64 + (i & 3)] = x[i];
            }
        } else {
            const int u2 = tid - 256;
            { const int t = u2 >> 2, db = u2 & 3; const float eg = gegc[t]; const LAS unsigned* qs = (const LAS unsigned*)(lds + GP_QB + t * GP_BSTR + 64 * db);
              float v[32];
#pragma unroll
              for (int e = 0; e < 16; ++e) { const unsigned wv = qs[e]; v[2 * e] = bflo(wv) * eg; v[2 * e + 1] = bfhi(wv) * eg; }
              v4u o4[4];
#pragma unroll
              for (int g = 0; g < 4; ++g) { o4[g].x = pk2(v[4 * g], v[4 * g + 1]); o4[g].y = pk2(v[4 * g + 2], v[4 * g + 3]); o4[g].z = pk2(v[16 + 4 * g], v[16 + 4 * g + 1]); o4[g].w = pk2(v[16 + 4 * g + 2], v[16 + 4 * g + 3]); }
              v4u* dst = (v4u*)(ops + GD_QD + t * 256 + 64 * db);
#pragma unroll
              for (int g = 0; g < 4; ++g) dst[g] = o4[g]; }
            { const int d = u2 >> 1, tb = u2 & 1; const float gl = ggc[63];
              float v[32];
#pragma unroll
              for (int e = 0; e < 32; ++e) { const int t = 32 * tb + e; v[e] = KF[t * 128 + d] * __expf(gl - ggc[t]); }
              v4u* dst = (v4u*)(ops + GD_KDT + d * 128 + 64 * tb);
#pragma unroll
              for (int g = 0; g < 4; ++g) { v4u o4; o4.x = pk2(v[4 * g], v[4 * g + 1]); o4.y = pk2(v[4 * g + 2], v[4 * g + 3]); o4.z = pk2(v[16 + 4 * g], v[16 + 4 * g + 1]); o4.w = pk2(v[16 + 4 * g + 2], v[16 + 4 * g + 3]); dst[g] = o4; } }
            if (u2 == 0) *(float*)(ops + GD_EGL) = gegc[63];
        }
        __syncthreads();
    }
}

constexpr int GS_WP = 0, GS_QD = 17408, GS_AI = 34816, GS_KDT = 44032, GS_BUF = 62464, GS_PART = 2 * GS_BUF;
constexpr size_t GD_QG_BYTES = (size_t)8 * 16 * 128 * 128 * 4, GD_PG_BYTES = (size_t)8 * 16 * 128 * 128 * 2;
template <int MODE> __device__ __forceinline__ void gdn_scan_phase(Frame& F, const unsigned char* OPS, float* QG, bf16* PG, const bf16* Z, const float* gnorm, bf16* MIX, int h, int g) {
    const int tid = opaque_tid(), lane = tid & 63, w = F.wave, fr = lane & 15, fg = lane >> 4;
    LAS unsigned char* lds = F.lds;
    const unsigned gofA = (unsigned)tid * 16u, lofA = (unsigned)((tid >> 4) * 272 + (tid & 15) * 16), lofB = (unsigned)((tid >> 3) * 144 + (tid & 7) * 16);
    f32x4v Sf[8];
#pragma unroll
    for (int t = 0; t < 8; ++t)
#pragma unroll
        for (int e = 0; e < 4; ++e) Sf[t][e] = (MODE == 1 && (16 * t + 4 * fg + e) == (16 * w + fr)) ? 1.f : 0.f;
    if (MODE == 2) {
        for (int gp = 0; gp < g; ++gp) {
            bf16x8 Sb[4];
#pragma unroll
            for (int s = 0; s < 4; ++s) { v4u t; t.x = cvtpk(Sf[2 * s][0], Sf[2 * s][1]); t.y = cvtpk(Sf[2 * s][2], Sf[2 * s][3]); t.z = cvtpk(Sf[2 * s + 1][0], Sf[2 * s + 1][1]); t.w = cvtpk(Sf[2 * s + 1][2], Sf[2 * s + 1][3]); Sb[s] = __builtin_bit_cast(bf16x8, t); }
            const float* qp = QG + ((size_t)((h * 16 + gp) * 8 + w) * 8) * 256 + lane * 4; const bf16* pp = PG + ((size_t)(h * 16 + gp) * 128 + fr) * 128 + 8 * fg;
#pragma unroll
            for (int t = 0; t < 8; ++t) { f32x4v a = *(const f32x4v*)(qp + t * 256);
#pragma unroll
                for (int s = 0; s < 4; ++s) a = __builtin_amdgcn_mfma_f32_16x16x32_bf16(*(const bf16x8*)(pp + (size_t)t * 16 * 128 + 32 * s), Sb[s], a, 0, 0, 0);
                Sf[t] = a; }
        }
    }
    v4u pre[7]; f32x4v upre[4]; float eglp = 1.f; unsigned zpre[16];
#define GS_LOAD(n) do { const unsigned char* o_ = OPS + (size_t)(h * 128 + (n)) * GD_UNIT; \
        pre[0] = *(const v4u*)(o_ + GD_WP + gofA); pre[1] = *(const v4u*)(o_ + GD_WP + gofA + 8192); pre[5] = *(const v4u*)(o_ + GD_KDT + gofA); pre[6] = *(const v4u*)(o_ + GD_KDT + gofA + 8192); \
        if (MODE == 2) { pre[2] = *(const v4u*)(o_ + GD_QD + gofA); pre[3] = *(const v4u*)(o_ + GD_QD + gofA + 8192); pre[4] = *(const v4u*)(o_ + GD_AI + gofA); \
            _Pragma("unroll") for (int m_ = 0; m_ < 4; ++m_) _Pragma("unroll") for (int e_ = 0; e_ < 4; ++e_) zpre[4 * m_ + e_] = Z[(size_t)(64 * (n) + 16 * m_ + 4 * fg + e_) * 1024 + h * 128 + 16 * w + fr]; } \
        if (MODE != 1) { _Pragma("unroll") for (int m_ = 0; m_ < 4; ++m_) upre[m_] = *(const f32x4v*)(o_ + GD_U + ((size_t)(w * 4 + m_) * 64 + lane) * 16); } \
        eglp = *(const float*)(o_ + GD_EGL); } while (0)
#define GS_STORE(buf) do { LAS unsigned char* b_ = lds + (buf) * GS_BUF; \
        *(LAS v4u*)(b_ + GS_WP + lofA) = pre[0]; *(LAS v4u*)(b_ + GS_WP + lofA + 32 * 272) = pre[1]; *(LAS v4u*)(b_ + GS_KDT + lofB) = pre[5]; *(LAS v4u*)(b_ + GS_KDT + lofB + 64 * 144) = pre[6]; \
        if (MODE == 2) { *(LAS v4u*)(b_ + GS_QD + lofA) = pre[2]; *(LAS v4u*)(b_ + GS_QD + lofA + 32 * 272) = pre[3]; *(LAS v4u*)(b_ + GS_AI + lofB) = pre[4]; } } while (0)
    const int n0 = 8 * g;
    GS_LOAD(n0); GS_STORE(0);
    f32x4v ucur[4]; float egl = eglp; unsigned zcur[16];
#pragma unroll
    for (int m = 0; m < 4; ++m) ucur[m] = (MODE == 1) ? (f32x4v){0.f, 0.f, 0.f, 0.f} : upre[m];
    if (MODE == 2) {
#pragma unroll
        for (int e = 0; e < 16; ++e) zcur[e] = zpre[e]; }
    __syncthreads();
    const unsigned aA = (unsigned)(fr * 272 + fg * 16), aB = (unsigned)(fr * 144 + fg * 16);
    const float gn = (MODE == 2) ? gnorm[16 * w + fr] : 0.f;
    int cb = 0;
    for (int nn = 0; nn < 8; ++nn) {
        const int n = n0 + nn;
        if (nn + 1 < 8) GS_LOAD(n + 1);
        LAS unsigned char* b = lds + cb * GS_BUF;
        bf16x8 Sb[4];
#pragma unroll
        for (int s = 0; s < 4; ++s) { v4u t; t.x = cvtpk(Sf[2 * s][0], Sf[2 * s][1]); t.y = cvtpk(Sf[2 * s][2], Sf[2 * s][3]); t.z = cvtpk(Sf[2 * s + 1][0], Sf[2 * s + 1][1]); t.w = cvtpk(Sf[2 * s + 1][2], Sf[2 * s + 1][3]); Sb[s] = __builtin_bit_cast(bf16x8, t); }
        f32x4v vn[4], oo[4];
#pragma unroll
        for (int m = 0; m < 4; ++m) { f32x4v a1 = {0.f, 0.f, 0.f, 0.f}, a2 = {0.f, 0.f, 0.f, 0.f};
#pragma unroll
            for (int s = 0; s < 4; ++s) { a1 = __builtin_amdgcn_mfma_f32_16x16x32_bf16(*(const LAS bf16x8*)(b + GS_WP + aA + m * 16 * 272 + s * 64), Sb[s], a1, 0, 0, 0);
                if (MODE == 2) a2 = __builtin_amdgcn_mfma_f32_16x16x32_bf16(*(const LAS bf16x8*)(b + GS_QD + aA + m * 16 * 272 + s * 64), Sb[s], a2, 0, 0, 0); }
            vn[m] = ucur[m] - a1; oo[m] = a2; }
        bf16x8 Vb[2];
#pragma unroll
        for (int s = 0; s < 2; ++s) { v4u t; t.x = cvtpk(vn[2 * s][0], vn[2 * s][1]); t.y = cvtpk(vn[2 * s][2], vn[2 * s][3]); t.z = cvtpk(vn[2 * s + 1][0], vn[2 * s + 1][1]); t.w = cvtpk(vn[2 * s + 1][2], vn[2 * s + 1][3]); Vb[s] = __builtin_bit_cast(bf16x8, t); }
        if (MODE == 2) {
#pragma unroll
            for (int m = 0; m < 4; ++m)
#pragma unroll
                for (int s = 0; s < 2; ++s) oo[m] = __builtin_amdgcn_mfma_f32_16x16x32_bf16(*(const LAS bf16x8*)(b + GS_AI + aB + m * 16 * 144 + s * 64), Vb[s], oo[m], 0, 0, 0);
        }
#pragma unroll
        for (int t = 0; t < 8; ++t) { f32x4v a = Sf[t] * egl;
#pragma unroll
            for (int s = 0; s < 2; ++s) a = __builtin_amdgcn_mfma_f32_16x16x32_bf16(*(const LAS bf16x8*)(b + GS_KDT + aB + t * 16 * 144 + s * 64), Vb[s], a, 0, 0, 0);
            Sf[t] = a; }
        LAS float* part = (LAS float*)(lds + GS_PART + (nn & 1) * 2048);
        if (MODE == 2) {
#pragma unroll
            for (int m = 0; m < 4; ++m)
#pragma unroll
                for (int e = 0; e < 4; ++e) { float q = oo[m][e] * oo[m][e]; q += shx(q, 1, lane); q += shx(q, 2, lane); q += shx(q, 4, lane); q += shx(q, 8, lane); if (fr == 0) part[(16 * m + 4 * fg + e) * 8 + w] = q; }
        }
        if (nn + 1 < 8) GS_STORE(cb ^ 1);
        __syncthreads();
        if (MODE == 2) {
#pragma unroll
            for (int m = 0; m < 4; ++m)
#pragma unroll
                for (int e = 0; e < 4; ++e) { const int t = 16 * m + 4 * fg + e; const f32x4v p0 = *(const LAS f32x4v*)(part + t * 8), p1 = *(const LAS f32x4v*)(part + t * 8 + 4);
                    const float tot = ((p0[0] + p0[1]) + (p0[2] + p0[3])) + ((p1[0] + p1[1]) + (p1[2] + p1[3])); const float rn = rsqrtf(tot * (1.0f / 128.0f) + EPS);
                    const size_t row = (size_t)(64 * n + t); const float z = bf2f(zcur[4 * m + e]);
                    MIX[row * DM + 1024 + h * 128 + 16 * w + fr] = (bf16)f2bf(oo[m][e] * rn * gn * silu_f(z)); }
        }
        if (nn + 1 < 8) {
#pragma unroll
            for (int m = 0; m < 4; ++m) ucur[m] = (MODE == 1) ? (f32x4v){0.f, 0.f, 0.f, 0.f} : upre[m];
            if (MODE == 2) {
#pragma unroll
                for (int e = 0; e < 16; ++e) zcur[e] = zpre[e]; }
            egl = eglp; }
        cb ^= 1;
    }
#undef GS_LOAD
#undef GS_STORE
    if (MODE == 0) { float* qp = QG + ((size_t)((h * 16 + g) * 8 + w) * 8) * 256 + lane * 4;
#pragma unroll
        for (int t = 0; t < 8; ++t) *(f32x4v*)(qp + t * 256) = Sf[t]; }
    if (MODE == 1) { const int col = 16 * w + fr; bf16* pp = PG + ((size_t)(h * 16 + g) * 128) * 128 + (col & 96) + perm_pos(col & 31);
#pragma unroll
        for (int t = 0; t < 8; ++t)
#pragma unroll
            for (int e = 0; e < 4; ++e) pp[(size_t)(16 * t + 4 * fg + e) * 128] = (bf16)f2bf(Sf[t][e]); }
    __syncthreads();
}
constexpr int GL_QP = 0, GL_AI = 32768, GL_KDT = 40960, GL_VT = 73728, GL_DL = 139264, GL_UNIT = 140288;
constexpr size_t GL_OPS_BYTES = (size_t)512 * GL_UNIT;
constexpr int GLP_GKL = 0, GLP_BC = 8192, GLP_QPB = 73728, GLP_KPB = 107520, GLP_STR = 528;
constexpr int NGRP = 16, GCH = 8;

__device__ __forceinline__ void gla_prep_phase(Frame& F, const bf16* H, const bf16* WGL, const float* w2, const float* b2, const bf16* GQ, const bf16* GK, const bf16* GV, unsigned char* OPS) {
    const int tid = opaque_tid(), lane = tid & 63, w = F.wave, fr = lane & 15, fg = lane >> 4;
    LAS unsigned char* lds = F.lds;
    LAS float* GKL = (LAS float*)(lds + GLP_GKL); LAS float* BC = (LAS float*)(lds + GLP_BC);
    for (int unit = blockIdx.x; unit < 512; unit += F.G) {
        const int h = unit & 3, n = unit >> 2, t0 = 64 * n;
        unsigned char* ops = OPS + (size_t)(h * 128 + n) * GL_UNIT;
        { const int m = w & 3, kh = w >> 2; f32x4v acc = {0.f, 0.f, 0.f, 0.f};
          const bf16* ap = H + (size_t)(t0 + 16 * m + fr) * DM + 1024 * kh + 8 * fg; const bf16* bp = WGL + (size_t)fr * DM + 1024 * kh + 8 * fg;
#pragma unroll 8
          for (int s = 0; s < 32; ++s) acc = __builtin_amdgcn_mfma_f32_16x16x32_bf16(*(const bf16x8*)(ap + 32 * s), *(const bf16x8*)(bp + 32 * s), acc, 0, 0, 0);
#pragma unroll
          for (int e = 0; e < 4; ++e) GKL[kh * 1024 + (16 * m + 4 * fg + e) * 16 + fr] = acc[e]; }
        __syncthreads();
        if (tid < 256) {
            const int c = tid; float wr[16];
#pragma unroll
            for (int r = 0; r < 16; ++r) wr[r] = w2[r * 1024 + h * 256 + c];
            const float bb = b2[h * 256 + c]; float bc = 0.f;
#pragma unroll 2
            for (int t = 0; t < 64; ++t) { float z = bb;
#pragma unroll
                for (int r4 = 0; r4 < 4; ++r4) { const f32x4v a0 = *(const LAS f32x4v*)(GKL + t * 16 + 4 * r4), a1 = *(const LAS f32x4v*)(GKL + 1024 + t * 16 + 4 * r4);
                    z += (a0[0] + a1[0]) * wr[4 * r4] + (a0[1] + a1[1]) * wr[4 * r4 + 1] + (a0[2] + a1[2]) * wr[4 * r4 + 2] + (a0[3] + a1[3]) * wr[4 * r4 + 3]; }
                bc += -softplus_f(-z) * 0.0625f; BC[t * 256 + c] = bc; }
        } else {
#pragma unroll 1
            for (int cc = 0; cc < 2; ++cc) { const int col = (tid - 256) + 256 * cc; const bf16* vp = GV + (size_t)t0 * 2048 + h * 512 + col; v4u* dst = (v4u*)(ops + GL_VT + col * 128);
#pragma unroll 2
                for (int t8 = 0; t8 < 8; ++t8) { unsigned x[8];
#pragma unroll
                    for (int e = 0; e < 8; ++e) x[e] = vp[(size_t)(8 * t8 + e) * 2048];
                    v4u o4; o4.x = x[0] | (x[1] << 16); o4.y = x[2] | (x[3] << 16); o4.z = x[4] | (x[5] << 16); o4.w = x[6] | (x[7] << 16); dst[t8] = o4; } }
        }
        __syncthreads();
        { const int t = tid >> 3, cb = tid & 7, c0 = 32 * cb;
          const v4u* qg = (const v4u*)(GQ + (size_t)(t0 + t) * 1024 + h * 256 + c0); const v4u* kg = (const v4u*)(GK + (size_t)(t0 + t) * 1024 + h * 256 + c0);
          float qv[32], kv[32];
#pragma unroll
          for (int e = 0; e < 4; ++e) { const v4u a = qg[e], b = kg[e];
              qv[8 * e] = bflo(a.x); qv[8 * e + 1] = bfhi(a.x); qv[8 * e + 2] = bflo(a.y); qv[8 * e + 3] = bfhi(a.y); qv[8 * e + 4] = bflo(a.z); qv[8 * e + 5] = bfhi(a.z); qv[8 * e + 6] = bflo(a.w); qv[8 * e + 7] = bfhi(a.w);
              kv[8 * e] = bflo(b.x); kv[8 * e + 1] = bfhi(b.x); kv[8 * e + 2] = bflo(b.y); kv[8 * e + 3] = bfhi(b.y); kv[8 * e + 4] = bflo(b.z); kv[8 * e + 5] = bfhi(b.z); kv[8 * e + 6] = bflo(b.w); kv[8 * e + 7] = bfhi(b.w); }
#pragma unroll
          for (int e4 = 0; e4 < 8; ++e4) { const f32x4v b4 = *(const LAS f32x4v*)(BC + t * 256 + c0 + 4 * e4);
#pragma unroll
              for (int j = 0; j < 4; ++j) { const float eb = __expf(b4[j]), ib = __expf(-b4[j]); qv[4 * e4 + j] *= eb * 0.0625f; kv[4 * e4 + j] *= ib; } }
          LAS v4u* ql = (LAS v4u*)(lds + GLP_QPB + t * GLP_STR + 64 * cb); LAS v4u* kl = (LAS v4u*)(lds + GLP_KPB + t * GLP_STR + 64 * cb);
#pragma unroll
          for (int e = 0; e < 4; ++e) { v4u a, b; a.x = pk2(qv[8 * e], qv[8 * e + 1]); a.y = pk2(qv[8 * e + 2], qv[8 * e + 3]); a.z = pk2(qv[8 * e + 4], qv[8 * e + 5]); a.w = pk2(qv[8 * e + 6], qv[8 * e + 7]);
              b.x = pk2(kv[8 * e], kv[8 * e + 1]); b.y = pk2(kv[8 * e + 2], kv[8 * e + 3]); b.z = pk2(kv[8 * e + 4], kv[8 * e + 5]); b.w = pk2(kv[8 * e + 6], kv[8 * e + 7]); ql[e] = a; kl[e] = b; }
          v4u* qd = (v4u*)(ops + GL_QP + t * 512 + 64 * cb);
#pragma unroll
          for (int g = 0; g < 4; ++g) { v4u o4; o4.x = pk2(qv[4 * g], qv[4 * g + 1]); o4.y = pk2(qv[4 * g + 2], qv[4 * g + 3]); o4.z = pk2(qv[16 + 4 * g], qv[16 + 4 * g + 1]); o4.w = pk2(qv[16 + 4 * g + 2], qv[16 + 4 * g + 3]); qd[g] = o4; } }
        __syncthreads();
#pragma unroll 1
        for (int tt = 0; tt < 2; ++tt) { const int task = 2 * w + tt, mi = task >> 2, nj = task & 3; const int j = 16 * nj + fr;
            if (mi >= nj) { f32x4v acc = {0.f, 0.f, 0.f, 0.f};
                const LAS unsigned char* ab = lds + GLP_QPB + (16 * mi + fr) * GLP_STR + 16 * fg; const LAS unsigned char* bb = lds + GLP_KPB + (16 * nj + fr) * GLP_STR + 16 * fg;
#pragma unroll
                for (int s = 0; s < 8; ++s) acc = __builtin_amdgcn_mfma_f32_16x16x32_bf16(*(const LAS bf16x8*)(ab + 64 * s), *(const LAS bf16x8*)(bb + 64 * s), acc, 0, 0, 0);
#pragma unroll
                for (int e = 0; e < 4; ++e) { const int i = 16 * mi + 4 * fg + e; *(bf16*)(ops + GL_AI + (i * 64 + j) * 2) = (bf16)f2bf(i >= j ? acc[e] : 0.f); }
            } else {
#pragma unroll
                for (int e = 0; e < 4; ++e) { const int i = 16 * mi + 4 * fg + e; *(bf16*)(ops + GL_AI + (i * 64 + j) * 2) = (bf16)0; } } }
        { const int c = tid >> 1, tb = tid & 1; const float el = __expf(BC[63 * 256 + c]); float v[32];
#pragma unroll
          for (int e = 0; e < 32; ++e) v[e] = bf2f(*(const LAS bf16*)(lds + GLP_KPB + (32 * tb + e) * GLP_STR + 2 * c)) * el;
          v4u* dst = (v4u*)(ops + GL_KDT + c * 128 + 64 * tb);
#pragma unroll
          for (int e = 0; e < 4; ++e) { v4u o4; o4.x = pk2(v[8 * e], v[8 * e + 1]); o4.y = pk2(v[8 * e + 2], v[8 * e + 3]); o4.z = pk2(v[8 * e + 4], v[8 * e + 5]); o4.w = pk2(v[8 * e + 6], v[8 * e + 7]); dst[e] = o4; }
          if (tid < 256) ((float*)(ops + GL_DL))[tid] = __expf(BC[63 * 256 + tid]); }
        __syncthreads();
    }
}

constexpr int GS2_QP = 0, GS2_AI = 33792, GS2_KDT = 43008, GS2_DL = 79872;
template <int PASS> __device__ __forceinline__ void gla_scan_phase(Frame& F, const unsigned char* OPS, float* E, float* DGP, float* OG) {
    if (blockIdx.x >= 256) return;
    const int tid = opaque_tid(), lane = tid & 63, w = F.wave, fr = lane & 15, fg = lane >> 4;
    const int idx = blockIdx.x, g = idx & 15, cb = (idx >> 4) & 3, h = idx >> 6;
    LAS unsigned char* lds = F.lds;
    const int colh = 128 * cb + 16 * w + fr;
    f32x4v Sf[16];
#pragma unroll
    for (int t = 0; t < 16; ++t) Sf[t] = (f32x4v){0.f, 0.f, 0.f, 0.f};
    const unsigned gof = (unsigned)tid * 16u;
    const unsigned lQ = (unsigned)((tid >> 5) * 528 + (tid & 31) * 16), lB = (unsigned)((tid >> 3) * 144 + (tid & 7) * 16);
    v4u pq[4], pa, pk[4], pd; v4u pv[2];
#define GL_LOAD(n) do { const unsigned char* o_ = OPS + (size_t)(h * 128 + (n)) * GL_UNIT; \
        if (PASS == 2) { _Pragma("unroll") for (int e_ = 0; e_ < 4; ++e_) pq[e_] = *(const v4u*)(o_ + GL_QP + gof + 8192 * e_); pa = *(const v4u*)(o_ + GL_AI + gof); } \
        _Pragma("unroll") for (int e_ = 0; e_ < 4; ++e_) pk[e_] = *(const v4u*)(o_ + GL_KDT + gof + 8192 * e_); \
        if (tid < 64) pd = *(const v4u*)(o_ + GL_DL + gof); \
        _Pragma("unroll") for (int s_ = 0; s_ < 2; ++s_) pv[s_] = *(const v4u*)(o_ + GL_VT + (size_t)colh * 128 + 64 * s_ + 16 * fg); } while (0)
    GL_LOAD(GCH * g);
    if (PASS == 2) {
        for (int gp = 0; gp < g; ++gp) { const float* ep = E + ((((size_t)(h * NGRP + gp) * 4 + cb) * 8 + w) * 16) * 256 + lane * 4; const float* dp = DGP + (size_t)(h * NGRP + gp) * 256;
#pragma unroll
            for (int t = 0; t < 16; ++t) { const f32x4v d4 = *(const f32x4v*)(dp + 16 * t + 4 * fg), e4 = *(const f32x4v*)(ep + t * 256); Sf[t] = Sf[t] * d4 + e4; } }
    }
#define GL_STORE() do { \
        if (PASS == 2) { _Pragma("unroll") for (int e_ = 0; e_ < 4; ++e_) *(LAS v4u*)(lds + GS2_QP + lQ + 16 * 528 * e_) = pq[e_]; *(LAS v4u*)(lds + GS2_AI + lB) = pa; } \
        _Pragma("unroll") for (int e_ = 0; e_ < 4; ++e_) *(LAS v4u*)(lds + GS2_KDT + lB + 64 * 144 * e_) = pk[e_]; \
        if (tid < 64) *(LAS v4u*)(lds + GS2_DL + gof) = pd; } while (0)
    const unsigned aQ = (unsigned)(fr * 528 + fg * 16), aB = (unsigned)(fr * 144 + fg * 16);
    float dprod = 1.0f;
    for (int nn = 0; nn < GCH; ++nn) {
        const int n = GCH * g + nn;
        __syncthreads();
        GL_STORE();
        bf16x8 Vb[2]; Vb[0] = __builtin_bit_cast(bf16x8, pv[0]); Vb[1] = __builtin_bit_cast(bf16x8, pv[1]);
        __syncthreads();
        if (nn + 1 < GCH) GL_LOAD(n + 1);
        if (PASS == 1 && cb == 0 && tid < 256) dprod *= *(const LAS float*)(lds + GS2_DL + 4 * tid);
        if (PASS == 2) {
            bf16x8 Sb[8];
#pragma unroll
            for (int s = 0; s < 8; ++s) { v4u t; t.x = cvtpk(Sf[2 * s][0], Sf[2 * s][1]); t.y = cvtpk(Sf[2 * s][2], Sf[2 * s][3]); t.z = cvtpk(Sf[2 * s + 1][0], Sf[2 * s + 1][1]); t.w = cvtpk(Sf[2 * s + 1][2], Sf[2 * s + 1][3]); Sb[s] = __builtin_bit_cast(bf16x8, t); }
#pragma unroll
            for (int m = 0; m < 4; ++m) { f32x4v a = {0.f, 0.f, 0.f, 0.f};
#pragma unroll
                for (int s = 0; s < 8; ++s) a = __builtin_amdgcn_mfma_f32_16x16x32_bf16(*(const LAS bf16x8*)(lds + GS2_QP + aQ + m * 16 * 528 + s * 64), Sb[s], a, 0, 0, 0);
#pragma unroll
                for (int s = 0; s < 2; ++s) a = __builtin_amdgcn_mfma_f32_16x16x32_bf16(*(const LAS bf16x8*)(lds + GS2_AI + aB + m * 16 * 144 + s * 64), Vb[s], a, 0, 0, 0);
                float* op = OG + (size_t)(64 * n + 16 * m + 4 * fg) * 2048 + h * 512 + colh;
#pragma unroll
                for (int e = 0; e < 4; ++e) op[(size_t)e * 2048] = a[e]; }
        }
#pragma unroll
        for (int t = 0; t < 16; ++t) { const f32x4v d4 = *(const LAS f32x4v*)(lds + GS2_DL + (16 * t + 4 * fg) * 4); f32x4v a = Sf[t] * d4;
#pragma unroll
            for (int s = 0; s < 2; ++s) a = __builtin_amdgcn_mfma_f32_16x16x32_bf16(*(const LAS bf16x8*)(lds + GS2_KDT + aB + t * 16 * 144 + s * 64), Vb[s], a, 0, 0, 0);
            Sf[t] = a; }
    }
#undef GL_LOAD
#undef GL_STORE
    if (PASS == 1) {
        float* ep = E + ((((size_t)(h * NGRP + g) * 4 + cb) * 8 + w) * 16) * 256 + lane * 4;
#pragma unroll
        for (int t = 0; t < 16; ++t) *(f32x4v*)(ep + t * 256) = Sf[t];
        if (cb == 0 && tid < 256) DGP[(size_t)(h * NGRP + g) * 256 + tid] = dprod;
    }
    __syncthreads();
}
#ifndef PROBE_KIND
#define PROBE_KIND 0
#endif
#define REPS(kind) ((PROBE_KIND == (kind) || ((kind) == 9 && (PROBE_KIND == 13 || PROBE_KIND == 14))) ? 2 : 1)
#define RUN(kind, ...) do { for (int rep_ = 0; rep_ < REPS(kind); ++rep_) { __VA_ARGS__; if (rep_ + 1 < REPS(kind)) xcd_barrier(bar); } } while (0)
constexpr int PPL = 10, NPH = 2 + PPL * NLAYER;
__global__ void __launch_bounds__(NWAVES * 64, 2) fwd(Args a) {
    extern __shared__ __attribute__((aligned(16))) unsigned char lds[];
    Frame F;
    F.lds = (LAS unsigned char*)lds; F.ldsg = lds; F.MISC = (volatile LAS unsigned*)(F.lds + MISC_OFF);
    F.wave = __builtin_amdgcn_readfirstlane((int)threadIdx.x >> 6);
    F.G = gridDim.x; F.gw = blockIdx.x * NWAVES + F.wave; F.NGW = F.G * NWAVES;
    F.ws = a.ws; F.ctl = (gu32*)(a.ws + WS_CTL);
    for (int u = threadIdx.x; u < (LDS_BYTES - LDSCTL_OFF) / 4; u += NWAVES * 64) ((LAS unsigned*)(F.lds + LDSCTL_OFF))[u] = 0u;
    __syncthreads();
    const int lo = a.ph_lo, hi = a.ph_hi;
    XcdBarrier bar; bar.bar = (unsigned*)(F.ctl + CW_BAR); bar.x = 0; bar.st = nullptr;
    if (hi - lo > 1) bar = xcd_barrier_post((unsigned*)(F.ctl + CW_BAR), F.MISC + 8);
#define IN(k) (lo <= (k) && (k) < hi)
#define SEAM(k) do { if (IN(k) && IN((k) + 1)) xcd_barrier(bar); } while (0)
    unsigned char* ws = a.ws;
    bf16* H = (bf16*)(ws + WS_H); bf16* MIX = (bf16*)(ws + WS_MIX); bf16* HID = (bf16*)(ws + WS_HID);
    float* SSQ = (float*)(ws + WS_SSQ); float* BA = (float*)(ws + WS_BA); const float* cosT = (const float*)(ws + WS_COS); const float* sinT = (const float*)(ws + WS_SIN);
    float* OG = (float*)(ws + WS_OG); const float* MODS = (const float*)(ws + WS_MODS);
    float* X = a.out;
    const int vcu = (F.G % 8 == 0) ? ((int)blockIdx.x % 8) * (F.G / 8) + (int)blockIdx.x / 8 : (int)blockIdx.x;

    if (IN(0)) { RUN(1, p0_prologue(F, a)); } SEAM(0);

    for (int L = 0; L < NLAYER; ++L) {
        const int base = 1 + PPL * L, i = L >> 1; const bool odd = (L & 1) != 0;
        const float* xin0 = (L == 0) ? (const float*)a.in[0] : (const float*)X;
        bf16* CQ = (bf16*)(ws + WS_PROJ); bf16* CKV = CQ + (size_t)TOK * 512; bf16* QKV = CKV + (size_t)TOK * 512; bf16* Z = QKV + (size_t)TOK * 3072;
        bf16* GQ = (bf16*)(ws + WS_PROJ); bf16* GK = GQ + (size_t)TOK * 1024; bf16* GV = GK + (size_t)TOK * 1024; bf16* GR = GV + (size_t)TOK * 2048;
        bf16* QH = (bf16*)(ws + WS_QH); bf16* KH = (bf16*)(ws + WS_KH); bf16* VT = (bf16*)(ws + WS_VT);
        unsigned char* GDOPS = ws + WS_SCR + 100 * MiB; unsigned char* GLOPS = ws + WS_SCR; float* GLE = (float*)(ws + WS_SCR + 72 * MiB); float* GLD = (float*)(ws + WS_SCR + 104 * MiB);

        if (IN(base + 0)) RUN(2, norm_phase<0>(F, a, xin0, (const float*)a.in[3] + (size_t)(2 * L) * DM, 2 * L, H, nullptr));
        SEAM(base + 0);
        if (IN(base + 1)) {
            if (!odd) { pg8::Gemm g{H, (const bf16*)(ws + WS_WEIN) + (size_t)i * EIN_NP * DM, TOK, EIN_NP, DM}; pg8::StaticOrder S; S.init(TOK, EIN_NP, F.G, (int)blockIdx.x);
                pg8::EpiEvenIn E{CQ, CKV, QKV, Z, KH, SSQ, BA, cosT, sinT};
                RUN(3, pg8::gemm_phase<pg8::EpiEvenIn, pg8::StaticOrder, true, true>(F.lds, g, S, E));
            } else { pg8::Gemm g{H, (const bf16*)(ws + WS_WOIN) + (size_t)i * OIN_NP * DM, TOK, OIN_NP, DM}; pg8::StaticOrder S; S.init(TOK, OIN_NP, F.G, (int)blockIdx.x);
                pg8::EpiOddIn E{GQ, GK, GV, GR};
                RUN(4, pg8::gemm_phase<pg8::EpiOddIn, pg8::StaticOrder, true, true>(F.lds, g, S, E)); }
        }
        SEAM(base + 1);
        if (IN(base + 2)) {
            if (!odd) { RUN(5,
                { pg8::Gemm g{CQ, (const bf16*)(ws + WS_WUQ) + (size_t)i * 1536 * 512, TOK, 1536, 512}; pg8::StaticOrder S; S.init(TOK, 1536, F.G, (int)blockIdx.x);
                  pg8::EpiUq E{QH, SSQ, cosT, sinT, 0.10411754112770776f};
                  pg8::gemm_phase<pg8::EpiUq, pg8::StaticOrder, true, true>(F.lds, g, S, E); }
                { pg8::Gemm g{CKV, (const bf16*)(ws + WS_WUKV) + (size_t)i * 2048 * 512, TOK, 2048, 512}; pg8::StaticOrder S; S.init(TOK, 2048, F.G, (int)blockIdx.x);
                  pg8::EpiUkv E{KH, VT, SSQ};
                  pg8::gemm_phase<pg8::EpiUkv, pg8::StaticOrder, true, true>(F.lds, g, S, E); }
                gdn_prep_phase(F, QKV, BA, (const float*)a.in[11] + (size_t)i * 4 * 3072, (const float*)a.in[12] + i * 8, (const float*)a.in[13] + i * 8, GDOPS));
            } else RUN(6, gla_prep_phase(F, H, (const bf16*)(ws + WS_WGL) + (size_t)i * 16 * DM, (const float*)a.in[17] + (size_t)i * 16 * 1024, (const float*)a.in[18] + i * 1024, GQ, GK, GV, GLOPS));
        }
        SEAM(base + 2);
        float* GDQ = (float*)(ws + WS_SCR + 192 * MiB); bf16* GDP = (bf16*)(ws + WS_SCR + 200 * MiB);
        if (IN(base + 3)) {
            if (!odd) { RUN(7, if (blockIdx.x < 256) { const int hh_ = (int)blockIdx.x >> 5, gg_ = ((int)blockIdx.x >> 1) & 15;
                    if (blockIdx.x & 1) gdn_scan_phase<1>(F, GDOPS, GDQ, GDP, Z, nullptr, MIX, hh_, gg_); else gdn_scan_phase<0>(F, GDOPS, GDQ, GDP, Z, nullptr, MIX, hh_, gg_); });
            } else RUN(8, gla_scan_phase<1>(F, GLOPS, GLE, GLD, OG));
        }
        SEAM(base + 3);
        if (IN(base + 4)) {
            if (!odd) { RUN(9,
                if (vcu < 128 && (PROBE_KIND != 14 || rep_ == 0)) gdn_scan_phase<2>(F, GDOPS, GDQ, GDP, Z, (const float*)a.in[14] + i * 128, MIX, vcu >> 4, vcu & 15);
                if (PROBE_KIND != 13 || rep_ == 0) attn_phase(F, QH, KH, VT, MIX, (float*)(ws + WS_SCR), (float*)(ws + WS_SCR + AT_OPART_BYTES), vcu, 0));
            } else RUN(10, gla_scan_phase<2>(F, GLOPS, GLE, GLD, OG));
        }
        SEAM(base + 4);
        if (IN(base + 5)) { if (odd) RUN(11, gatenorm_phase<512>(F, OG, 2048, (const float*)a.in[19] + i * 512, GR, 2048, MIX, 0)); else attn_merge_phase(F, (const float*)(ws + WS_SCR), (const float*)(ws + WS_SCR + AT_OPART_BYTES), MIX, 0); }
        SEAM(base + 5);
        if (IN(base + 6)) {
            const bf16* Wt = odd ? (const bf16*)(ws + WS_WOOUT) + (size_t)i * DM * DM : (const bf16*)(ws + WS_WEOUT) + (size_t)i * DM * DM;
            pg8::Gemm g{MIX, Wt, TOK, DM, DM}; pg8::StaticOrder S; S.init(TOK, DM, F.G, (int)blockIdx.x);
            pg8::EpiResid E{xin0, X, MODS + (size_t)(2 * L) * 2048};
            pg8::gemm_phase<pg8::EpiResid, pg8::StaticOrder, true, true>(F.lds, g, S, E);
        }
        SEAM(base + 6);
        if (IN(base + 7)) norm_phase<0>(F, a, X, (const float*)a.in[3] + (size_t)(2 * L + 1) * DM, 2 * L + 1, H, nullptr);
        SEAM(base + 7);
        if (IN(base + 8)) {
            pg8::Gemm g{H, (const bf16*)(ws + WS_W13) + (size_t)L * 2 * DFF * DM, TOK, 2 * DFF, DM}; pg8::StaticOrder S; S.init(TOK, 2 * DFF, F.G, (int)blockIdx.x);
            pg8::EpiFfnUp E{HID};
            RUN(12, pg8::gemm_phase<pg8::EpiFfnUp, pg8::StaticOrder, true, true>(F.lds, g, S, E));
        }
        SEAM(base + 8);
        if (IN(base + 9)) {
            pg8::Gemm g{HID, (const bf16*)(ws + WS_W2) + (size_t)L * DM * DFF, TOK, DM, DFF}; pg8::StaticOrder S; S.init(TOK, DM, F.G, (int)blockIdx.x);
            pg8::EpiResid E{X, X, MODS + (size_t)(2 * L + 1) * 2048};
            pg8::gemm_phase<pg8::EpiResid, pg8::StaticOrder, true, true>(F.lds, g, S, E);
        }
        SEAM(base + 9);
    }
    if (IN(NPH - 1)) norm_phase<1>(F, a, X, (const float*)a.in[24], 0, nullptr, X);
#undef IN
#undef SEAM
}

extern "C" void kernel_launch(void* const* d_in, const int* in_sizes, int n_in, void* d_out, int out_size, void* d_ws, size_t ws_size, hipStream_t stream) {
    static int grid = 0;
    if (grid == 0) {
        if (n_in != 25 || out_size != TOK * DM || ws_size < WS_END) { fprintf(stderr, "kernel_launch: unexpected shapes (n_in %d, out %d, ws %zu < %zu)\n", n_in, out_size, ws_size, (size_t)WS_END); grid = -1; return; }
        int dev = 0, cus = 0;
        if (hipGetDevice(&dev) != hipSuccess || hipDeviceGetAttribute(&cus, hipDeviceAttributeMultiprocessorCount, dev) != hipSuccess) { grid = -1; return; }
        if (hipFuncSetAttribute((const void*)fwd, hipFuncAttributeMaxDynamicSharedMemorySize, LDS_BYTES) != hipSuccess) { fprintf(stderr, "kernel_launch: hipFuncSetAttribute failed\n"); grid = -1; return; }
        int per_cu = 0; (void)hipOccupancyMaxActiveBlocksPerMultiprocessor(&per_cu, (const void*)fwd, NWAVES * 64, LDS_BYTES); (void)hipGetLastError();
        if (per_cu < 1) fprintf(stderr, "kernel_launch: occupancy query reports %d blocks per CU\n", per_cu);
        grid = cus;
    }
    if (grid < 0) return;
    (void)hipMemsetAsync((char*)d_ws + WS_CTL, 0, CTL_ZERO_BYTES, stream);
    Args a{};
    for (int i = 0; i < 25; ++i) a.in[i] = d_in[i];
    a.out = (float*)d_out; a.ws = (unsigned char*)d_ws;
    auto run = [&](int lo, int hi) { a.ph_lo = lo; a.ph_hi = hi; hipLaunchKernelGGL(fwd, dim3(grid), dim3(NWAVES * 64), LDS_BYTES, stream, a); };
#if defined(MK_PER_PHASE)
    for (int p = 0; p < NPH; ++p) run(p, p + 1);
#else
    run(0, NPH);
#endif
}
```

Before: 5.549 ms.

## Retune scan, attention and gatenorm phases with scheduled MFMA batches and bf16 intermediates

Bundles many changes. The GLA output buffer becomes bf16 and is staged through LDS for coalesced stores, and gatenorm is specialized for it. Attention and GLA inner loops batch LDS fragment loads ahead of MFMA groups with sched barriers, and attention skips the output rescale when no lane's max changed. Also included: a weighted attention work split, a register-buffered GDN conv, a split accumulator in the triangular solve, prologue work partitioning, a GLA block remap, and moving the GDN output gate into a separate phase. These aim to cut memory traffic and LDS latency stalls. The trade-offs are higher register pressure and extra bf16 rounding.

Measured after the change: 5.228 ms. -5.8%, faster.

```diff
diff --git a/kernel.hip b/kernel.hip
--- a/kernel.hip
+++ b/kernel.hip
@@ -423,8 +423,7 @@
 __device__ __forceinline__ void p0_prologue(Frame& F, const Args& a) {
     LAS float* scr = (LAS float*)(F.lds + F.wave * 16640);
     const int tid = opaque_tid(), lane = tid & 63;
-    int g = F.gw;
-    for (; g < ADA_TASKS; g += F.NGW) {
+    if (F.gw < ADA_TASKS) { const int g = F.gw;
         const int m = g / 192, rem = g - m * 192, cg = rem >> 3, ks = rem & 7;
         const float* W = (const float*)a.in[4] + (size_t)m * DM * 6144 + (size_t)(ks * 256) * 6144 + cg * 256 + 4 * lane;
         const float* cvec = (const float*)a.in[1] + ks * 256;
@@ -433,10 +432,15 @@
         for (int k = 0; k < 256; ++k) { const float cv = cvec[k]; const float sc = cv / (1.0f + __expf(-cv)); const f32x4 w = *(const f32x4*)(W + (size_t)k * 6144); acc += w * sc; }
         *(f32x4*)((float*)(a.ws + WS_MODP) + ((size_t)(m * 8 + ks)) * 6144 + cg * 256 + 4 * lane) = acc;
     }
-    g -= ADA_TASKS;
-    { int mi = 0, mstart = 0; WDesc d = get_wdesc(a, 0);
-      for (;;) { while (mi < 24 && g >= mstart + d.nitems) { mstart += d.nitems; ++mi; if (mi < 24) d = get_wdesc(a, mi); }
-          if (mi >= 24) break; p0_item(d, scr, g - mstart, lane); g += F.NGW; } }
+    { int T = 0;
+      for (int mi = 0; mi < 24; ++mi) T += get_wdesc(a, mi).nitems;
+      int g, gstep, glim;
+      if (F.NGW > ADA_TASKS + 64) { const int cut = (ADA_TASKS * 22 < T) ? ADA_TASKS * 22 : T;
+          if (F.gw < ADA_TASKS) { g = F.gw; gstep = ADA_TASKS; glim = cut; } else { g = cut + (F.gw - ADA_TASKS); gstep = F.NGW - ADA_TASKS; glim = T; } }
+      else { g = F.gw; gstep = F.NGW; glim = T; }
+      int mi = 0, mstart = 0; WDesc d = get_wdesc(a, 0);
+      while (g < glim) { while (mi < 23 && g >= mstart + d.nitems) { mstart += d.nitems; ++mi; d = get_wdesc(a, mi); }
+          p0_item(d, scr, g - mstart, lane); g += gstep; } }
     { const size_t per = (size_t)(EIN_NP - EIN_SRC) * DM / 8;
       for (size_t i = (size_t)blockIdx.x * 512 + tid; i < 2 * per; i += (size_t)F.G * 512) { const size_t l = i / per, r = i - l * per;
           *(v4u*)((bf16*)(a.ws + WS_WEIN) + l * EIN_NP * DM + (size_t)EIN_SRC * DM + r * 8) = (v4u){0u, 0u, 0u, 0u}; } }
@@ -473,22 +477,24 @@
     }
     __syncthreads();
 }
-template <int HD> __device__ __forceinline__ void gatenorm_phase(Frame& F, const float* OG, int ogld, const float* gnorm, const bf16* gatein, int gld, bf16* MIX, int mixoff) {
-    constexpr int NC = (HD == 128) ? 1024 : 2048, PER = NC / 64, LPH = HD / PER;
+__device__ __forceinline__ void gatenorm_phase(Frame& F, const bf16* OG, const float* gnorm, const bf16* gatein, bf16* MIX) {
     const int lane_l = opaque_tid() & 63; int gw_l = F.gw; asm volatile("" : "+s"(gw_l));
     for (int m = gw_l; m < TOK; m += F.NGW) {
-        const float* orow = OG + (size_t)m * ogld + PER * lane_l; float v[PER]; float s = 0.f;
-#pragma unroll
-        for (int j = 0; j < PER; j += 4) { const f32x4 t = *(const f32x4*)(orow + j); v[j] = t[0]; v[j + 1] = t[1]; v[j + 2] = t[2]; v[j + 3] = t[3]; s += (t[0] * t[0] + t[1] * t[1]) + (t[2] * t[2] + t[3] * t[3]); }
-#pragma unroll
-        for (int o = 1; o < LPH; o <<= 1) s += shx(s, o, lane_l);
-        const float r = rsqrtf(s * (1.0f / HD) + EPS);
-        const int cbase = PER * lane_l, hc = cbase % HD;
-        const bf16* zr = gatein + (size_t)m * gld + cbase; bf16* out = MIX + (size_t)m * DM + mixoff + cbase;
-#pragma unroll
-        for (int j = 0; j < PER; j += 8) { const v4u zz = *(const v4u*)(zr + j); float z[8] = {bflo(zz.x), bfhi(zz.x), bflo(zz.y), bfhi(zz.y), bflo(zz.z), bfhi(zz.z), bflo(zz.w), bfhi(zz.w)}; float o8[8];
-#pragma unroll
-            for (int e = 0; e < 8; ++e) o8[e] = v[j + e] * r * gnorm[hc + j + e] * silu_f(z[e]);
+        const v4u* orow = (const v4u*)(OG + (size_t)m * DM + 32 * lane_l); float v[32]; float s = 0.f;
+#pragma unroll
+        for (int j = 0; j < 4; ++j) { const v4u t = orow[j]; v[8 * j] = bflo(t.x); v[8 * j + 1] = bfhi(t.x); v[8 * j + 2] = bflo(t.y); v[8 * j + 3] = bfhi(t.y); v[8 * j + 4] = bflo(t.z); v[8 * j + 5] = bfhi(t.z); v[8 * j + 6] = bflo(t.w); v[8 * j + 7] = bfhi(t.w); }
+#pragma unroll
+        for (int j = 0; j < 32; ++j) s += v[j] * v[j];
+#pragma unroll
+        for (int o = 1; o < 16; o <<= 1) s += shx(s, o, lane_l);
+        const float r = rsqrtf(s * (1.0f / 512.0f) + EPS);
+        const int cbase = 32 * lane_l, hc = cbase & 511;
+        const bf16* zr = gatein + (size_t)m * DM + cbase; bf16* out = MIX + (size_t)m * DM + cbase;
+#pragma unroll
+        for (int j = 0; j < 32; j += 8) { const v4u zz = *(const v4u*)(zr + j); float z[8] = {bflo(zz.x), bfhi(zz.x), bflo(zz.y), bfhi(zz.y), bflo(zz.z), bfhi(zz.z), bflo(zz.w), bfhi(zz.w)}; float o8[8];
+            const f32x4 g0 = *(const f32x4*)(gnorm + hc + j), g1 = *(const f32x4*)(gnorm + hc + j + 4); const float gg[8] = {g0[0], g0[1], g0[2], g0[3], g1[0], g1[1], g1[2], g1[3]};
+#pragma unroll
+            for (int e = 0; e < 8; ++e) o8[e] = v[j + e] * r * gg[e] * silu_f(z[e]);
             v4u w; w.x = pk2(o8[0], o8[1]); w.y = pk2(o8[2], o8[3]); w.z = pk2(o8[4], o8[5]); w.w = pk2(o8[6], o8[7]); *(v4u*)(out + j) = w; }
     }
 }
@@ -564,9 +570,11 @@
 constexpr int AT_KSTR = 400, AT_VSTR = 136;
 constexpr int AT_KBYTES = 64 * AT_KSTR, AT_VBYTES = 128 * AT_VSTR, AT_BUF = AT_KBYTES + AT_VBYTES;
 constexpr size_t AT_OPART_BYTES = (size_t)256 * 3 * 256 * 128 * 4;
-constexpr int AT_NSLOW = 128, AT_WSLOW = 19, AT_WFAST = 25;
-__device__ __forceinline__ int at_start(int c, int nb) { const long cw = (c < AT_NSLOW) ? (long)AT_WSLOW * c : (long)AT_WSLOW * AT_NSLOW + (long)AT_WFAST * (c - AT_NSLOW);
-    const long W = (long)AT_WSLOW * AT_NSLOW + (long)AT_WFAST * (nb - AT_NSLOW); return (int)((cw * AT_TILES) / W); }
+constexpr int AT_NSLOW = 128, AT_WA = 642, AT_WB = 9, AT_WF = 746;
+__device__ __forceinline__ int at_start(int c, int nb) {
+    long cw; if (c < AT_NSLOW) { const int q = c >> 4, r = c & 15; cw = (long)q * (16 * AT_WA - 120 * AT_WB) + (long)r * AT_WA - (long)AT_WB * (r * (r - 1) / 2); }
+    else cw = 8L * (16 * AT_WA - 120 * AT_WB) + (long)AT_WF * (c - AT_NSLOW);
+    const long W = 8L * (16 * AT_WA - 120 * AT_WB) + (long)AT_WF * (nb - AT_NSLOW); return (int)((cw * AT_TILES) / W); }
 __device__ __forceinline__ void at_decode(int s, int& h, int& i, int& j) {
     h = s / AT_TILES_HEAD; const int r = s - h * AT_TILES_HEAD;
     int ii = (int)((sqrtf(1.0f + 2.0f * (float)r) - 1.0f) * 0.5f);
@@ -630,12 +638,23 @@
                 f32x16 s0, s1;
 #pragma unroll
                 for (int e = 0; e < 16; ++e) { s0[e] = 0.f; s1[e] = 0.f; }
-#pragma unroll
-                for (int s = 0; s < 12; ++s) {
-                    const bf16x8 a0 = *(const LAS bf16x8*)(kb + aK + s * 32), a1 = *(const LAS bf16x8*)(kb + aK + 32 * AT_KSTR + s * 32);
-                    s0 = __builtin_amdgcn_mfma_f32_32x32x16_bf16(a0, qf[s], s0, 0, 0, 0);
-                    s1 = __builtin_amdgcn_mfma_f32_32x32x16_bf16(a1, qf[s], s1, 0, 0, 0);
-                }
+#define AT_KF(kh, s) (*(const LAS bf16x8*)(kb + aK + (kh) * 32 * AT_KSTR + (s) * 32))
+#define AT_KR(dst, s0_) do { _Pragma("unroll") for (int s_ = 0; s_ < 3; ++s_) { dst[2 * s_] = AT_KF(0, (s0_) + s_); dst[2 * s_ + 1] = AT_KF(1, (s0_) + s_); } } while (0)
+#define AT_KM(src, s0_) do { _Pragma("unroll") for (int s_ = 0; s_ < 3; ++s_) { s0 = __builtin_amdgcn_mfma_f32_32x32x16_bf16(src[2 * s_], qf[(s0_) + s_], s0, 0, 0, 0); s1 = __builtin_amdgcn_mfma_f32_32x32x16_bf16(src[2 * s_ + 1], qf[(s0_) + s_], s1, 0, 0, 0); } } while (0)
+                bf16x8 kfa[6];
+                AT_KR(kfa, 0);
+                __builtin_amdgcn_sched_barrier(0);
+                AT_KM(kfa, 0); AT_KR(kfa, 3);
+                __builtin_amdgcn_sched_barrier(0);
+                AT_KM(kfa, 3); AT_KR(kfa, 6);
+                __builtin_amdgcn_sched_barrier(0);
+                AT_KM(kfa, 6); AT_KR(kfa, 9);
+                __builtin_amdgcn_sched_barrier(0);
+                AT_KM(kfa, 9);
+                __builtin_amdgcn_sched_barrier(0);
+#undef AT_KF
+#undef AT_KR
+#undef AT_KM
                 if (diag) {
                     const int kq = 64 * j + 4 * hh - qrow;
 #pragma unroll
@@ -651,24 +670,33 @@
 #pragma unroll
                 for (int e = 0; e < 16; ++e) { s0[e] = fexp2(s0[e] - mn); s1[e] = fexp2(s1[e] - mn); ps += s0[e] + s1[e]; }
                 l = l * alpha + ps;
-#pragma unroll
-                for (int d = 0; d < 4; ++d)
-#pragma unroll
-                    for (int e = 0; e < 16; ++e) o[d][e] *= alpha;
+                if (__builtin_amdgcn_ballot_w64(alpha != 1.0f) != 0ull) {
+#pragma unroll
+                    for (int d = 0; d < 4; ++d)
+#pragma unroll
+                        for (int e = 0; e < 16; ++e) o[d][e] *= alpha; }
                 bf16x8 pf[4];
                 { v4u t;
                   t.x = cvtpk(s0[0], s0[1]); t.y = cvtpk(s0[2], s0[3]); t.z = cvtpk(s0[4], s0[5]); t.w = cvtpk(s0[6], s0[7]); pf[0] = __builtin_bit_cast(bf16x8, t);
                   t.x = cvtpk(s0[8], s0[9]); t.y = cvtpk(s0[10], s0[11]); t.z = cvtpk(s0[12], s0[13]); t.w = cvtpk(s0[14], s0[15]); pf[1] = __builtin_bit_cast(bf16x8, t);
                   t.x = cvtpk(s1[0], s1[1]); t.y = cvtpk(s1[2], s1[3]); t.z = cvtpk(s1[4], s1[5]); t.w = cvtpk(s1[6], s1[7]); pf[2] = __builtin_bit_cast(bf16x8, t);
                   t.x = cvtpk(s1[8], s1[9]); t.y = cvtpk(s1[10], s1[11]); t.z = cvtpk(s1[12], s1[13]); t.w = cvtpk(s1[14], s1[15]); pf[3] = __builtin_bit_cast(bf16x8, t); }
-#pragma unroll
-                for (int d = 0; d < 4; ++d)
-#pragma unroll
-                    for (int ks = 0; ks < 4; ++ks) {
-                        const v2u lo = *(const LAS v2u*)(kb + aV + d * 32 * AT_VSTR + ks * 32), hi = *(const LAS v2u*)(kb + aV + d * 32 * AT_VSTR + ks * 32 + 16);
-                        const v4u av = {lo.x, lo.y, hi.x, hi.y};
-                        o[d] = __builtin_amdgcn_mfma_f32_32x32x16_bf16(__builtin_bit_cast(bf16x8, av), pf[ks], o[d], 0, 0, 0);
-                    }
+#define AT_VF(d, ks, dst) do { const v2u lo_ = *(const LAS v2u*)(kb + aV + (d) * 32 * AT_VSTR + (ks) * 32), hi_ = *(const LAS v2u*)(kb + aV + (d) * 32 * AT_VSTR + (ks) * 32 + 16); \
+                    const v4u av_ = {lo_.x, lo_.y, hi_.x, hi_.y}; dst = __builtin_bit_cast(bf16x8, av_); } while (0)
+                bf16x8 vfa[8];
+#pragma unroll
+                for (int e = 0; e < 8; ++e) AT_VF(e >> 2, e & 3, vfa[e]);
+                __builtin_amdgcn_sched_barrier(0);
+#pragma unroll
+                for (int e = 0; e < 8; ++e) { const int d_ = e & 1, ks_ = e >> 1; o[d_] = __builtin_amdgcn_mfma_f32_32x32x16_bf16(vfa[4 * d_ + ks_], pf[ks_], o[d_], 0, 0, 0); }
+                __builtin_amdgcn_sched_barrier(0);
+#pragma unroll
+                for (int e = 0; e < 8; ++e) AT_VF(2 + (e >> 2), e & 3, vfa[e]);
+                __builtin_amdgcn_sched_barrier(0);
+#pragma unroll
+                for (int e = 0; e < 8; ++e) { const int d_ = e & 1, ks_ = e >> 1; o[2 + d_] = __builtin_amdgcn_mfma_f32_32x32x16_bf16(vfa[4 * d_ + ks_], pf[ks_], o[2 + d_], 0, 0, 0); }
+                __builtin_amdgcn_sched_barrier(0);
+#undef AT_VF
             }
             if (j + 1 < j1) AT_STORE(cb ^ 1);
             __syncthreads();
@@ -736,14 +764,13 @@
             float w0[4], w1[4];
 #pragma unroll
             for (int j = 0; j < 4; ++j) { w0[j] = convw[j * 3072 + ch]; w1[j] = convw[j * 3072 + ch + 1]; }
-            float a0[3], a1[3];
-#pragma unroll
-            for (int j = 0; j < 3; ++j) { const int tt = t0 + 32 * rh - 3 + j; unsigned v = 0u; if (tt >= 0) v = *(const unsigned*)(QKV + (size_t)tt * 3072 + ch); a0[j] = bflo(v); a1[j] = bfhi(v); }
+            unsigned xv[35];
+#pragma unroll
+            for (int j = 0; j < 35; ++j) { const int tt = t0 + 32 * rh - 3 + j; xv[j] = (tt >= 0) ? *(const unsigned*)(QKV + (size_t)tt * 3072 + ch) : 0u; }
             LAS float* dst = (seg == 0 ? XF : seg == 1 ? KF : VF) + 2 * cp;
-#pragma unroll 4
-            for (int t = 0; t < 32; ++t) { const int tt = t0 + 32 * rh + t; const unsigned v = *(const unsigned*)(QKV + (size_t)tt * 3072 + ch); const float c0 = bflo(v), c1 = bfhi(v);
-                const float y0 = w0[0] * a0[0] + w0[1] * a0[1] + w0[2] * a0[2] + w0[3] * c0, y1 = w1[0] * a1[0] + w1[1] * a1[1] + w1[2] * a1[2] + w1[3] * c1;
-                a0[0] = a0[1]; a0[1] = a0[2]; a0[2] = c0; a1[0] = a1[1]; a1[1] = a1[2]; a1[2] = c1;
+#pragma unroll
+            for (int t = 0; t < 32; ++t) {
+                const float y0 = w0[0] * bflo(xv[t]) + w0[1] * bflo(xv[t + 1]) + w0[2] * bflo(xv[t + 2]) + w0[3] * bflo(xv[t + 3]), y1 = w1[0] * bfhi(xv[t]) + w1[1] * bfhi(xv[t + 1]) + w1[2] * bfhi(xv[t + 2]) + w1[3] * bfhi(xv[t + 3]);
                 dst[(32 * rh + t) * 128] = silu_f(y0); dst[(32 * rh + t) * 128 + 1] = silu_f(y1); }
         }
         __syncthreads();
@@ -790,11 +817,11 @@
             for (int i = 0; i < 64; ++i) x[i] = 0.f;
 #pragma unroll
             for (int i = 0; i < 64; ++i) {
-                float acc = bsrc[i * 128] * facp[i];
+                float acc = bsrc[i * 128] * facp[i], acc2 = 0.f;
 #pragma unroll
                 for (int j4 = 0; j4 < 16; ++j4) if (4 * j4 < i) { const f32x4v l4 = *(const LAS f32x4v*)(LM + i * GP_LSTR + 4 * j4);
-                    acc -= l4[0] * x[4 * j4]; acc -= l4[1] * x[4 * j4 + 1]; acc -= l4[2] * x[4 * j4 + 2]; acc -= l4[3] * x[4 * j4 + 3]; }
-                x[i] = acc;
+                    acc -= l4[0] * x[4 * j4]; acc2 -= l4[1] * x[4 * j4 + 1]; acc -= l4[2] * x[4 * j4 + 2]; acc2 -= l4[3] * x[4 * j4 + 3]; }
+                x[i] = acc + acc2;
                 __builtin_amdgcn_sched_barrier(0);
             }
             if (isw) {
@@ -831,51 +858,67 @@
     }
 }
 
-constexpr int GS_WP = 0, GS_QD = 17408, GS_AI = 34816, GS_KDT = 44032, GS_BUF = 62464, GS_PART = 2 * GS_BUF;
+constexpr int GS_WP = 0, GS_QD = 17408, GS_AI = 34816, GS_KDT = 44032, GS_BUF = 62464, GS_OT = 2 * GS_BUF;
 constexpr size_t GD_QG_BYTES = (size_t)8 * 16 * 128 * 128 * 4, GD_PG_BYTES = (size_t)8 * 16 * 128 * 128 * 2;
-template <int MODE> __device__ __forceinline__ void gdn_scan_phase(Frame& F, const unsigned char* OPS, float* QG, bf16* PG, const bf16* Z, const float* gnorm, bf16* MIX, int h, int g) {
+#define LDS_BAR() do { asm volatile("s_waitcnt lgkmcnt(0)" ::: "memory"); __builtin_amdgcn_s_barrier(); asm volatile("" ::: "memory"); } while (0)
+template <int MODE> __device__ __forceinline__ void gdn_scan_phase(Frame& F, const unsigned char* OPS, float* QG, bf16* PG, const float* gnorm, bf16* MIX, int h, int g) {
     const int tid = opaque_tid(), lane = tid & 63, w = F.wave, fr = lane & 15, fg = lane >> 4;
     LAS unsigned char* lds = F.lds;
     const unsigned gofA = (unsigned)tid * 16u, lofA = (unsigned)((tid >> 4) * 272 + (tid & 15) * 16), lofB = (unsigned)((tid >> 3) * 144 + (tid & 7) * 16);
-    f32x4v Sf[8];
-#pragma unroll
-    for (int t = 0; t < 8; ++t)
-#pragma unroll
-        for (int e = 0; e < 4; ++e) Sf[t][e] = (MODE == 1 && (16 * t + 4 * fg + e) == (16 * w + fr)) ? 1.f : 0.f;
-    if (MODE == 2) {
-        for (int gp = 0; gp < g; ++gp) {
-            bf16x8 Sb[4];
-#pragma unroll
-            for (int s = 0; s < 4; ++s) { v4u t; t.x = cvtpk(Sf[2 * s][0], Sf[2 * s][1]); t.y = cvtpk(Sf[2 * s][2], Sf[2 * s][3]); t.z = cvtpk(Sf[2 * s + 1][0], Sf[2 * s + 1][1]); t.w = cvtpk(Sf[2 * s + 1][2], Sf[2 * s + 1][3]); Sb[s] = __builtin_bit_cast(bf16x8, t); }
-            const float* qp = QG + ((size_t)((h * 16 + gp) * 8 + w) * 8) * 256 + lane * 4; const bf16* pp = PG + ((size_t)(h * 16 + gp) * 128 + fr) * 128 + 8 * fg;
-#pragma unroll
-            for (int t = 0; t < 8; ++t) { f32x4v a = *(const f32x4v*)(qp + t * 256);
-#pragma unroll
-                for (int s = 0; s < 4; ++s) a = __builtin_amdgcn_mfma_f32_16x16x32_bf16(*(const bf16x8*)(pp + (size_t)t * 16 * 128 + 32 * s), Sb[s], a, 0, 0, 0);
-                Sf[t] = a; }
-        }
-    }
-    v4u pre[7]; f32x4v upre[4]; float eglp = 1.f; unsigned zpre[16];
+    const unsigned aA = (unsigned)(fr * 272 + fg * 16), aB = (unsigned)(fr * 144 + fg * 16);
+    const int n0 = 8 * g;
+    v4u pre[7]; f32x4v upre[4]; float eglp = 1.f;
 #define GS_LOAD(n) do { const unsigned char* o_ = OPS + (size_t)(h * 128 + (n)) * GD_UNIT; \
         pre[0] = *(const v4u*)(o_ + GD_WP + gofA); pre[1] = *(const v4u*)(o_ + GD_WP + gofA + 8192); pre[5] = *(const v4u*)(o_ + GD_KDT + gofA); pre[6] = *(const v4u*)(o_ + GD_KDT + gofA + 8192); \
-        if (MODE == 2) { pre[2] = *(const v4u*)(o_ + GD_QD + gofA); pre[3] = *(const v4u*)(o_ + GD_QD + gofA + 8192); pre[4] = *(const v4u*)(o_ + GD_AI + gofA); \
-            _Pragma("unroll") for (int m_ = 0; m_ < 4; ++m_) _Pragma("unroll") for (int e_ = 0; e_ < 4; ++e_) zpre[4 * m_ + e_] = Z[(size_t)(64 * (n) + 16 * m_ + 4 * fg + e_) * 1024 + h * 128 + 16 * w + fr]; } \
+        if (MODE == 2) { pre[2] = *(const v4u*)(o_ + GD_QD + gofA); pre[3] = *(const v4u*)(o_ + GD_QD + gofA + 8192); pre[4] = *(const v4u*)(o_ + GD_AI + gofA); } \
         if (MODE != 1) { _Pragma("unroll") for (int m_ = 0; m_ < 4; ++m_) upre[m_] = *(const f32x4v*)(o_ + GD_U + ((size_t)(w * 4 + m_) * 64 + lane) * 16); } \
         eglp = *(const float*)(o_ + GD_EGL); } while (0)
 #define GS_STORE(buf) do { LAS unsigned char* b_ = lds + (buf) * GS_BUF; \
         *(LAS v4u*)(b_ + GS_WP + lofA) = pre[0]; *(LAS v4u*)(b_ + GS_WP + lofA + 32 * 272) = pre[1]; *(LAS v4u*)(b_ + GS_KDT + lofB) = pre[5]; *(LAS v4u*)(b_ + GS_KDT + lofB + 64 * 144) = pre[6]; \
         if (MODE == 2) { *(LAS v4u*)(b_ + GS_QD + lofA) = pre[2]; *(LAS v4u*)(b_ + GS_QD + lofA + 32 * 272) = pre[3]; *(LAS v4u*)(b_ + GS_AI + lofB) = pre[4]; } } while (0)
-    const int n0 = 8 * g;
-    GS_LOAD(n0); GS_STORE(0);
-    f32x4v ucur[4]; float egl = eglp; unsigned zcur[16];
+    f32x4v Sf[8];
+#pragma unroll
+    for (int t = 0; t < 8; ++t)
+#pragma unroll
+        for (int e = 0; e < 4; ++e) Sf[t][e] = (MODE == 1 && (16 * t + 4 * fg + e) == (16 * w + fr)) ? 1.f : 0.f;
+    GS_LOAD(n0);
+    if (MODE == 2 && g > 0) {
+        v4u pp[4]; f32x4v qpre[8], qcur[8];
+#define GF_LOAD(gp) do { const unsigned char* p_ = (const unsigned char*)(PG + (size_t)(h * 16 + (gp)) * 16384); const float* q_ = QG + ((size_t)((h * 16 + (gp)) * 8 + w) * 8) * 256 + lane * 4; \
+        _Pragma("unroll") for (int e_ = 0; e_ < 4; ++e_) pp[e_] = *(const v4u*)(p_ + gofA + 8192 * e_); _Pragma("unroll") for (int t_ = 0; t_ < 8; ++t_) qpre[t_] = *(const f32x4v*)(q_ + t_ * 256); } while (0)
+#define GF_STORE(buf) do { LAS unsigned char* b_ = lds + (buf) * GS_BUF; _Pragma("unroll") for (int e_ = 0; e_ < 4; ++e_) *(LAS v4u*)(b_ + lofA + 32 * 272 * e_) = pp[e_]; } while (0)
+        GF_LOAD(0); GF_STORE(0);
+#pragma unroll
+        for (int t = 0; t < 8; ++t) qcur[t] = qpre[t];
+        LDS_BAR();
+        for (int gp = 0; gp < g; ++gp) {
+            if (gp + 1 < g) GF_LOAD(gp + 1);
+            const LAS unsigned char* b = lds + (gp & 1) * GS_BUF;
+            bf16x8 Sb[4];
+#pragma unroll
+            for (int s = 0; s < 4; ++s) { v4u t; t.x = cvtpk(Sf[2 * s][0], Sf[2 * s][1]); t.y = cvtpk(Sf[2 * s][2], Sf[2 * s][3]); t.z = cvtpk(Sf[2 * s + 1][0], Sf[2 * s + 1][1]); t.w = cvtpk(Sf[2 * s + 1][2], Sf[2 * s + 1][3]); Sb[s] = __builtin_bit_cast(bf16x8, t); }
+#pragma unroll
+            for (int t = 0; t < 8; ++t) { f32x4v a = qcur[t];
+#pragma unroll
+                for (int s = 0; s < 4; ++s) a = __builtin_amdgcn_mfma_f32_16x16x32_bf16(*(const LAS bf16x8*)(b + aA + t * 16 * 272 + s * 64), Sb[s], a, 0, 0, 0);
+                Sf[t] = a; }
+            if (gp + 1 < g) { GF_STORE((gp + 1) & 1);
+#pragma unroll
+                for (int t = 0; t < 8; ++t) qcur[t] = qpre[t]; }
+            LDS_BAR();
+        }
+#undef GF_LOAD
+#undef GF_STORE
+    }
+    GS_STORE(0);
+    f32x4v ucur[4]; float egl = eglp;
 #pragma unroll
     for (int m = 0; m < 4; ++m) ucur[m] = (MODE == 1) ? (f32x4v){0.f, 0.f, 0.f, 0.f} : upre[m];
+    LDS_BAR();
+    f32x4v gn4[4];
     if (MODE == 2) {
 #pragma unroll
-        for (int e = 0; e < 16; ++e) zcur[e] = zpre[e]; }
-    __syncthreads();
-    const unsigned aA = (unsigned)(fr * 272 + fg * 16), aB = (unsigned)(fr * 144 + fg * 16);
-    const float gn = (MODE == 2) ? gnorm[16 * w + fr] : 0.f;
+        for (int e = 0; e < 4; ++e) gn4[e] = *(const f32x4v*)(gnorm + 16 * (tid & 7) + 4 * e); }
     int cb = 0;
     for (int nn = 0; nn < 8; ++nn) {
         const int n = n0 + nn;
@@ -905,30 +948,33 @@
 #pragma unroll
             for (int s = 0; s < 2; ++s) a = __builtin_amdgcn_mfma_f32_16x16x32_bf16(*(const LAS bf16x8*)(b + GS_KDT + aB + t * 16 * 144 + s * 64), Vb[s], a, 0, 0, 0);
             Sf[t] = a; }
-        LAS float* part = (LAS float*)(lds + GS_PART + (nn & 1) * 2048);
         if (MODE == 2) {
 #pragma unroll
             for (int m = 0; m < 4; ++m)
 #pragma unroll
-                for (int e = 0; e < 4; ++e) { float q = oo[m][e] * oo[m][e]; q += shx(q, 1, lane); q += shx(q, 2, lane); q += shx(q, 4, lane); q += shx(q, 8, lane); if (fr == 0) part[(16 * m + 4 * fg + e) * 8 + w] = q; }
+                for (int e = 0; e < 4; ++e) *(LAS bf16*)(lds + GS_OT + (16 * m + 4 * fg + e) * 272 + (16 * w + fr) * 2) = (bf16)f2bf(oo[m][e]);
         }
         if (nn + 1 < 8) GS_STORE(cb ^ 1);
-        __syncthreads();
+        LDS_BAR();
         if (MODE == 2) {
-#pragma unroll
-            for (int m = 0; m < 4; ++m)
-#pragma unroll
-                for (int e = 0; e < 4; ++e) { const int t = 16 * m + 4 * fg + e; const f32x4v p0 = *(const LAS f32x4v*)(part + t * 8), p1 = *(const LAS f32x4v*)(part + t * 8 + 4);
-                    const float tot = ((p0[0] + p0[1]) + (p0[2] + p0[3])) + ((p1[0] + p1[1]) + (p1[2] + p1[3])); const float rn = rsqrtf(tot * (1.0f / 128.0f) + EPS);
-                    const size_t row = (size_t)(64 * n + t); const float z = bf2f(zcur[4 * m + e]);
-                    MIX[row * DM + 1024 + h * 128 + 16 * w + fr] = (bf16)f2bf(oo[m][e] * rn * gn * silu_f(z)); }
+            const int t = tid >> 3, sg = tid & 7;
+            const v4u r0 = *(const LAS v4u*)(lds + GS_OT + t * 272 + sg * 32), r1 = *(const LAS v4u*)(lds + GS_OT + t * 272 + sg * 32 + 16);
+            float v[16] = {bflo(r0.x), bfhi(r0.x), bflo(r0.y), bfhi(r0.y), bflo(r0.z), bfhi(r0.z), bflo(r0.w), bfhi(r0.w), bflo(r1.x), bfhi(r1.x), bflo(r1.y), bfhi(r1.y), bflo(r1.z), bfhi(r1.z), bflo(r1.w), bfhi(r1.w)};
+            float q = 0.f;
+#pragma unroll
+            for (int e = 0; e < 16; ++e) q += v[e] * v[e];
+            q += shx(q, 1, lane); q += shx(q, 2, lane); q += shx(q, 4, lane);
+            const float rn = rsqrtf(q * (1.0f / 128.0f) + EPS);
+            v4u o0, o1;
+            o0.x = pk2(v[0] * rn * gn4[0][0], v[1] * rn * gn4[0][1]); o0.y = pk2(v[2] * rn * gn4[0][2], v[3] * rn * gn4[0][3]); o0.z = pk2(v[4] * rn * gn4[1][0], v[5] * rn * gn4[1][1]); o0.w = pk2(v[6] * rn * gn4[1][2], v[7] * rn * gn4[1][3]);
+            o1.x = pk2(v[8] * rn * gn4[2][0], v[9] * rn * gn4[2][1]); o1.y = pk2(v[10] * rn * gn4[2][2], v[11] * rn * gn4[2][3]); o1.z = pk2(v[12] * rn * gn4[3][0], v[13] * rn * gn4[3][1]); o1.w = pk2(v[14] * rn * gn4[3][2], v[15] * rn * gn4[3][3]);
+            bf16* op = MIX + (size_t)(64 * n + t) * DM + 1024 + h * 128 + 16 * sg;
+            *(v4u*)op = o0; *(v4u*)(op + 8) = o1;
+            LDS_BAR();
         }
         if (nn + 1 < 8) {
 #pragma unroll
             for (int m = 0; m < 4; ++m) ucur[m] = (MODE == 1) ? (f32x4v){0.f, 0.f, 0.f, 0.f} : upre[m];
-            if (MODE == 2) {
-#pragma unroll
-                for (int e = 0; e < 16; ++e) zcur[e] = zpre[e]; }
             egl = eglp; }
         cb ^= 1;
     }
@@ -943,6 +989,17 @@
 #pragma unroll
             for (int e = 0; e < 4; ++e) pp[(size_t)(16 * t + 4 * fg + e) * 128] = (bf16)f2bf(Sf[t][e]); }
     __syncthreads();
+}
+__device__ __forceinline__ void gdn_gate_phase(Frame& F, const bf16* Z, bf16* MIX) {
+    const int lane = opaque_tid() & 63; int gw_l = F.gw; asm volatile("" : "+s"(gw_l));
+    for (int m = gw_l; m < TOK; m += F.NGW) {
+        bf16* op = MIX + (size_t)m * DM + 1024 + 16 * lane; const bf16* zp = Z + (size_t)m * 1024 + 16 * lane;
+#pragma unroll
+        for (int j = 0; j < 2; ++j) { const v4u a = *(const v4u*)(op + 8 * j), z = *(const v4u*)(zp + 8 * j); v4u o;
+            o.x = pk2(bflo(a.x) * silu_f(bflo(z.x)), bfhi(a.x) * silu_f(bfhi(z.x))); o.y = pk2(bflo(a.y) * silu_f(bflo(z.y)), bfhi(a.y) * silu_f(bfhi(z.y)));
+            o.z = pk2(bflo(a.z) * silu_f(bflo(z.z)), bfhi(a.z) * silu_f(bfhi(z.z))); o.w = pk2(bflo(a.w) * silu_f(bflo(z.w)), bfhi(a.w) * silu_f(bfhi(z.w)));
+            *(v4u*)(op + 8 * j) = o; }
+    }
 }
 constexpr int GL_QP = 0, GL_AI = 32768, GL_KDT = 40960, GL_VT = 73728, GL_DL = 139264, GL_UNIT = 140288;
 constexpr size_t GL_OPS_BYTES = (size_t)512 * GL_UNIT;
@@ -963,21 +1020,24 @@
 #pragma unroll
           for (int e = 0; e < 4; ++e) GKL[kh * 1024 + (16 * m + 4 * fg + e) * 16 + fr] = acc[e]; }
         __syncthreads();
-        if (tid < 256) {
-            const int c = tid; float wr[16];
-#pragma unroll
-            for (int r = 0; r < 16; ++r) wr[r] = w2[r * 1024 + h * 256 + c];
-            const float bb = b2[h * 256 + c]; float bc = 0.f;
-#pragma unroll 2
-            for (int t = 0; t < 64; ++t) { float z = bb;
-#pragma unroll
-                for (int r4 = 0; r4 < 4; ++r4) { const f32x4v a0 = *(const LAS f32x4v*)(GKL + t * 16 + 4 * r4), a1 = *(const LAS f32x4v*)(GKL + 1024 + t * 16 + 4 * r4);
-                    z += (a0[0] + a1[0]) * wr[4 * r4] + (a0[1] + a1[1]) * wr[4 * r4 + 1] + (a0[2] + a1[2]) * wr[4 * r4 + 2] + (a0[3] + a1[3]) * wr[4 * r4 + 3]; }
-                bc += -softplus_f(-z) * 0.0625f; BC[t * 256 + c] = bc; }
+        { const int c = tid & 255, th = tid >> 8; float wr[16];
+#pragma unroll
+          for (int r = 0; r < 16; ++r) wr[r] = w2[r * 1024 + h * 256 + c];
+          const float bb = b2[h * 256 + c];
+#pragma unroll 4
+          for (int tt = 0; tt < 32; ++tt) { const int t = 32 * th + tt; float z = bb;
+#pragma unroll
+              for (int r4 = 0; r4 < 4; ++r4) { const f32x4v a0 = *(const LAS f32x4v*)(GKL + t * 16 + 4 * r4), a1 = *(const LAS f32x4v*)(GKL + 1024 + t * 16 + 4 * r4);
+                  z += (a0[0] + a1[0]) * wr[4 * r4] + (a0[1] + a1[1]) * wr[4 * r4 + 1] + (a0[2] + a1[2]) * wr[4 * r4 + 2] + (a0[3] + a1[3]) * wr[4 * r4 + 3]; }
+              BC[t * 256 + c] = -softplus_f(-z) * 0.0625f; } }
+        __syncthreads();
+        if (tid < 256) { float bc = 0.f;
+#pragma unroll 8
+            for (int t = 0; t < 64; ++t) { bc += BC[t * 256 + tid]; BC[t * 256 + tid] = bc; }
         } else {
 #pragma unroll 1
             for (int cc = 0; cc < 2; ++cc) { const int col = (tid - 256) + 256 * cc; const bf16* vp = GV + (size_t)t0 * 2048 + h * 512 + col; v4u* dst = (v4u*)(ops + GL_VT + col * 128);
-#pragma unroll 2
+#pragma unroll
                 for (int t8 = 0; t8 < 8; ++t8) { unsigned x[8];
 #pragma unroll
                     for (int e = 0; e < 8; ++e) x[e] = vp[(size_t)(8 * t8 + e) * 2048];
@@ -1025,11 +1085,12 @@
     }
 }
 
-constexpr int GS2_QP = 0, GS2_AI = 33792, GS2_KDT = 43008, GS2_DL = 79872;
-template <int PASS> __device__ __forceinline__ void gla_scan_phase(Frame& F, const unsigned char* OPS, float* E, float* DGP, float* OG) {
+constexpr int GS2_QP = 0, GS2_AI = 33792, GS2_KDT = 43008, GS2_DL = 79872, GS2_OT = 80896;
+template <int PASS> __device__ __forceinline__ void gla_scan_phase(Frame& F, const unsigned char* OPS, float* E, float* DGP, bf16* OG) {
     if (blockIdx.x >= 256) return;
     const int tid = opaque_tid(), lane = tid & 63, w = F.wave, fr = lane & 15, fg = lane >> 4;
-    const int idx = blockIdx.x, g = idx & 15, cb = (idx >> 4) & 3, h = idx >> 6;
+    const int idx = (F.G == 256) ? ((int)blockIdx.x & 7) * 32 + ((int)blockIdx.x >> 3) : (int)blockIdx.x;
+    const int g = idx & 15, cb = (idx >> 4) & 3, h = idx >> 6;
     LAS unsigned char* lds = F.lds;
     const int colh = 128 * cb + 16 * w + fr;
     f32x4v Sf[16];
@@ -1057,31 +1118,58 @@
     float dprod = 1.0f;
     for (int nn = 0; nn < GCH; ++nn) {
         const int n = GCH * g + nn;
-        __syncthreads();
+        LDS_BAR();
         GL_STORE();
         bf16x8 Vb[2]; Vb[0] = __builtin_bit_cast(bf16x8, pv[0]); Vb[1] = __builtin_bit_cast(bf16x8, pv[1]);
-        __syncthreads();
+        LDS_BAR();
         if (nn + 1 < GCH) GL_LOAD(n + 1);
         if (PASS == 1 && cb == 0 && tid < 256) dprod *= *(const LAS float*)(lds + GS2_DL + 4 * tid);
         if (PASS == 2) {
             bf16x8 Sb[8];
 #pragma unroll
             for (int s = 0; s < 8; ++s) { v4u t; t.x = cvtpk(Sf[2 * s][0], Sf[2 * s][1]); t.y = cvtpk(Sf[2 * s][2], Sf[2 * s][3]); t.z = cvtpk(Sf[2 * s + 1][0], Sf[2 * s + 1][1]); t.w = cvtpk(Sf[2 * s + 1][2], Sf[2 * s + 1][3]); Sb[s] = __builtin_bit_cast(bf16x8, t); }
-#pragma unroll
-            for (int m = 0; m < 4; ++m) { f32x4v a = {0.f, 0.f, 0.f, 0.f};
-#pragma unroll
-                for (int s = 0; s < 8; ++s) a = __builtin_amdgcn_mfma_f32_16x16x32_bf16(*(const LAS bf16x8*)(lds + GS2_QP + aQ + m * 16 * 528 + s * 64), Sb[s], a, 0, 0, 0);
-#pragma unroll
-                for (int s = 0; s < 2; ++s) a = __builtin_amdgcn_mfma_f32_16x16x32_bf16(*(const LAS bf16x8*)(lds + GS2_AI + aB + m * 16 * 144 + s * 64), Vb[s], a, 0, 0, 0);
-                float* op = OG + (size_t)(64 * n + 16 * m + 4 * fg) * 2048 + h * 512 + colh;
-#pragma unroll
-                for (int e = 0; e < 4; ++e) op[(size_t)e * 2048] = a[e]; }
-        }
-#pragma unroll
-        for (int t = 0; t < 16; ++t) { const f32x4v d4 = *(const LAS f32x4v*)(lds + GS2_DL + (16 * t + 4 * fg) * 4); f32x4v a = Sf[t] * d4;
-#pragma unroll
-            for (int s = 0; s < 2; ++s) a = __builtin_amdgcn_mfma_f32_16x16x32_bf16(*(const LAS bf16x8*)(lds + GS2_KDT + aB + t * 16 * 144 + s * 64), Vb[s], a, 0, 0, 0);
-            Sf[t] = a; }
+            f32x4v oa[4];
+#pragma unroll
+            for (int m = 0; m < 4; ++m) oa[m] = (f32x4v){0.f, 0.f, 0.f, 0.f};
+#pragma unroll
+            for (int sp = 0; sp < 4; ++sp) { bf16x8 fq[8];
+#pragma unroll
+                for (int e = 0; e < 8; ++e) fq[e] = *(const LAS bf16x8*)(lds + GS2_QP + aQ + (e >> 1) * 16 * 528 + (2 * sp + (e & 1)) * 64);
+                __builtin_amdgcn_sched_barrier(0);
+#pragma unroll
+                for (int e = 0; e < 8; ++e) { const int m_ = e & 3, ss_ = e >> 2; oa[m_] = __builtin_amdgcn_mfma_f32_16x16x32_bf16(fq[2 * m_ + ss_], Sb[2 * sp + ss_], oa[m_], 0, 0, 0); }
+                __builtin_amdgcn_sched_barrier(0); }
+            { bf16x8 fa[8];
+#pragma unroll
+              for (int e = 0; e < 8; ++e) fa[e] = *(const LAS bf16x8*)(lds + GS2_AI + aB + (e >> 1) * 16 * 144 + (e & 1) * 64);
+              __builtin_amdgcn_sched_barrier(0);
+#pragma unroll
+              for (int e = 0; e < 8; ++e) { const int m_ = e & 3, ss_ = e >> 2; oa[m_] = __builtin_amdgcn_mfma_f32_16x16x32_bf16(fa[2 * m_ + ss_], Vb[ss_], oa[m_], 0, 0, 0); }
+              __builtin_amdgcn_sched_barrier(0); }
+#pragma unroll
+            for (int m = 0; m < 4; ++m)
+#pragma unroll
+                for (int e = 0; e < 4; ++e) *(LAS bf16*)(lds + GS2_OT + (16 * m + 4 * fg + e) * 272 + (16 * w + fr) * 2) = (bf16)f2bf(oa[m][e]);
+        }
+#pragma unroll
+        for (int tp = 0; tp < 4; ++tp) { bf16x8 fk[8]; f32x4v d4[4];
+#pragma unroll
+            for (int e = 0; e < 8; ++e) fk[e] = *(const LAS bf16x8*)(lds + GS2_KDT + aB + (4 * tp + (e >> 1)) * 16 * 144 + (e & 1) * 64);
+#pragma unroll
+            for (int tt = 0; tt < 4; ++tt) d4[tt] = *(const LAS f32x4v*)(lds + GS2_DL + (16 * (4 * tp + tt) + 4 * fg) * 4);
+            __builtin_amdgcn_sched_barrier(0);
+#pragma unroll
+            for (int tt = 0; tt < 4; ++tt) Sf[4 * tp + tt] = Sf[4 * tp + tt] * d4[tt];
+#pragma unroll
+            for (int e = 0; e < 8; ++e) { const int tt_ = e & 3, ss_ = e >> 2; Sf[4 * tp + tt_] = __builtin_amdgcn_mfma_f32_16x16x32_bf16(fk[2 * tt_ + ss_], Vb[ss_], Sf[4 * tp + tt_], 0, 0, 0); }
+            __builtin_amdgcn_sched_barrier(0); }
+        if (PASS == 2) {
+            LDS_BAR();
+            const int t = tid >> 3, sg = tid & 7;
+            const v4u r0 = *(const LAS v4u*)(lds + GS2_OT + t * 272 + sg * 32), r1 = *(const LAS v4u*)(lds + GS2_OT + t * 272 + sg * 32 + 16);
+            bf16* op = OG + (size_t)(64 * n + t) * 2048 + h * 512 + 128 * cb + 16 * sg;
+            *(v4u*)op = r0; *(v4u*)(op + 8) = r1;
+        }
     }
 #undef GL_LOAD
 #undef GL_STORE
@@ -1116,7 +1204,7 @@
     unsigned char* ws = a.ws;
     bf16* H = (bf16*)(ws + WS_H); bf16* MIX = (bf16*)(ws + WS_MIX); bf16* HID = (bf16*)(ws + WS_HID);
     float* SSQ = (float*)(ws + WS_SSQ); float* BA = (float*)(ws + WS_BA); const float* cosT = (const float*)(ws + WS_COS); const float* sinT = (const float*)(ws + WS_SIN);
-    float* OG = (float*)(ws + WS_OG); const float* MODS = (const float*)(ws + WS_MODS);
+    bf16* OG = (bf16*)(ws + WS_OG); const float* MODS = (const float*)(ws + WS_MODS);
     float* X = a.out;
     const int vcu = (F.G % 8 == 0) ? ((int)blockIdx.x % 8) * (F.G / 8) + (int)blockIdx.x / 8 : (int)blockIdx.x;
 
@@ -1156,18 +1244,18 @@
         float* GDQ = (float*)(ws + WS_SCR + 192 * MiB); bf16* GDP = (bf16*)(ws + WS_SCR + 200 * MiB);
         if (IN(base + 3)) {
             if (!odd) { RUN(7, if (blockIdx.x < 256) { const int hh_ = (int)blockIdx.x >> 5, gg_ = ((int)blockIdx.x >> 1) & 15;
-                    if (blockIdx.x & 1) gdn_scan_phase<1>(F, GDOPS, GDQ, GDP, Z, nullptr, MIX, hh_, gg_); else gdn_scan_phase<0>(F, GDOPS, GDQ, GDP, Z, nullptr, MIX, hh_, gg_); });
+                    if (blockIdx.x & 1) gdn_scan_phase<1>(F, GDOPS, GDQ, GDP, nullptr, MIX, hh_, gg_); else gdn_scan_phase<0>(F, GDOPS, GDQ, GDP, nullptr, MIX, hh_, gg_); });
             } else RUN(8, gla_scan_phase<1>(F, GLOPS, GLE, GLD, OG));
         }
         SEAM(base + 3);
         if (IN(base + 4)) {
             if (!odd) { RUN(9,
-                if (vcu < 128 && (PROBE_KIND != 14 || rep_ == 0)) gdn_scan_phase<2>(F, GDOPS, GDQ, GDP, Z, (const float*)a.in[14] + i * 128, MIX, vcu >> 4, vcu & 15);
+                if (vcu < 128 && (PROBE_KIND != 14 || rep_ == 0)) gdn_scan_phase<2>(F, GDOPS, GDQ, GDP, (const float*)a.in[14] + i * 128, MIX, vcu >> 4, vcu & 15);
                 if (PROBE_KIND != 13 || rep_ == 0) attn_phase(F, QH, KH, VT, MIX, (float*)(ws + WS_SCR), (float*)(ws + WS_SCR + AT_OPART_BYTES), vcu, 0));
             } else RUN(10, gla_scan_phase<2>(F, GLOPS, GLE, GLD, OG));
         }
         SEAM(base + 4);
-        if (IN(base + 5)) { if (odd) RUN(11, gatenorm_phase<512>(F, OG, 2048, (const float*)a.in[19] + i * 512, GR, 2048, MIX, 0)); else attn_merge_phase(F, (const float*)(ws + WS_SCR), (const float*)(ws + WS_SCR + AT_OPART_BYTES), MIX, 0); }
+        if (IN(base + 5)) { if (odd) RUN(11, gatenorm_phase(F, OG, (const float*)a.in[19] + i * 512, GR, MIX)); else { attn_merge_phase(F, (const float*)(ws + WS_SCR), (const float*)(ws + WS_SCR + AT_OPART_BYTES), MIX, 0); gdn_gate_phase(F, Z, MIX); } }
         SEAM(base + 5);
         if (IN(base + 6)) {
             const bf16* Wt = odd ? (const bf16*)(ws + WS_WOOUT) + (size_t)i * DM * DM : (const bf16*)(ws + WS_WEOUT) + (size_t)i * DM * DM;
@@ -1191,6 +1279,7 @@
         }
         SEAM(base + 9);
     }
+    if (PROBE_KIND == 20) { for (int r_ = 0; r_ < 40; ++r_) xcd_barrier(bar); }
     if (IN(NPH - 1)) norm_phase<1>(F, a, X, (const float*)a.in[24], 0, nullptr, X);
 #undef IN
 #undef SEAM
```
